# Kernel optimization log

Hardware: AMD Instinct MI355X
Metric: run time of the kernel (lower is better)

## Reference

```python
"""Hybrid decoder block: parallel RG-LRU + S5 token mixers with sigmoid-gated merge, post-LN DeepNorm residuals, squared-ReLU MLP.

Inputs: x (BATCH, SEQ, D_MODEL) float32 plus per-layer parameters stacked on a leading DEPTH axis.
Output: (BATCH, SEQ, D_MODEL).

Per layer:
  z = x @ W_in, split into [rglru_x | rglru_gate | ssm_u | gate_A | gate_B]
  y_A = (RG-LRU(conv4(rglru_x)) * gelu(rglru_gate)) @ W_A
  y_B = GLU(gelu(S5(ssm_u)))                       -> D_MODEL
  x   = LN(alpha * x + (sigmoid(gate_A) * y_A + sigmoid(gate_B) * y_B) @ W_out)
  x   = LN(alpha * x + relu(x @ W_up + b_up)^2 @ W_down + b_down)
"""
import math
import jax, jax.numpy as jnp
from jax import lax

D_MODEL = 2048
BATCH = 2
SEQ = 8192
DEPTH = 1

D_RNN = D_MODEL
RG_HEADS = 16
RG_HEAD_DIM = D_RNN // RG_HEADS
CONV_WIDTH = 4
RG_C = 8.0
D_SSM = D_MODEL // 2
SSM_GROUP = 16
SSM_GROUPS = D_SSM // SSM_GROUP
SSM_STATE = 64
D_FF = 4 * D_MODEL
D_IN = 2 * D_RNN + D_SSM + 2 * D_MODEL
LN_EPS = 1e-5


def _layernorm(x, g, b):
    xf = x.astype(jnp.float32)
    mu = jnp.mean(xf, axis=-1, keepdims=True)
    var = jnp.mean(jnp.square(xf - mu), axis=-1, keepdims=True)
    y = (xf - mu) * lax.rsqrt(var + LN_EPS)
    return (y * g.astype(jnp.float32) + b.astype(jnp.float32)).astype(x.dtype)


def _real_linear_scan(a, b):
    def combine(c1, c2):
        a1, b1 = c1
        a2, b2 = c2
        return a1 * a2, a2 * b1 + b2
    _, h = lax.associative_scan(combine, (a, b), axis=1)
    return h


def _complex_linear_scan(a_re, a_im, b_re, b_im):
    def combine(c1, c2):
        a1r, a1i, b1r, b1i = c1
        a2r, a2i, b2r, b2i = c2
        ar = a2r * a1r - a2i * a1i
        ai = a2r * a1i + a2i * a1r
        br = a2r * b1r - a2i * b1i + b2r
        bi = a2r * b1i + a2i * b1r + b2i
        return ar, ai, br, bi
    _, _, h_re, h_im = lax.associative_scan(combine, (a_re, a_im, b_re, b_im), axis=1)
    return h_re, h_im


def _causal_depthwise_conv(x, w, bias):
    c = x.shape[-1]
    y = lax.conv_general_dilated(
        x, w[:, None, :].astype(x.dtype), window_strides=(1,),
        padding=[(CONV_WIDTH - 1, 0)], dimension_numbers=("NWC", "WIO", "NWC"),
        feature_group_count=c)
    return y + bias


def _rglru_branch(xr, gate, conv_w, conv_b, wa, ba, wx, bx, lam, w_a_out):
    bsz, s, _ = xr.shape
    xc = _causal_depthwise_conv(xr, conv_w, conv_b)
    xh = xc.reshape(bsz, s, RG_HEADS, RG_HEAD_DIM)
    r = jax.nn.sigmoid(jnp.einsum("bshi,hij->bshj", xh, wa) + ba).reshape(bsz, s, D_RNN)
    i = jax.nn.sigmoid(jnp.einsum("bshi,hij->bshj", xh, wx) + bx).reshape(bsz, s, D_RNN)
    log_a = (-RG_C * r.astype(jnp.float32)) * jax.nn.softplus(-lam.astype(jnp.float32))
    a = jnp.exp(log_a)
    mult = jnp.sqrt(-jnp.expm1(2.0 * log_a))
    b = mult * (i.astype(jnp.float32) * xc.astype(jnp.float32))
    h = _real_linear_scan(a, b).astype(xr.dtype)
    return (h * jax.nn.gelu(gate)) @ w_a_out


def _s5_branch(u, a_re, a_im, log_dt, b_re, b_im, c_re, c_im, d, glu_w, glu_v):
    bsz, s, _ = u.shape
    uf = u.astype(jnp.float32).reshape(bsz, s, SSM_GROUPS, SSM_GROUP)
    dt = jnp.exp(log_dt.astype(jnp.float32))[:, None]
    lr = jnp.minimum(a_re.astype(jnp.float32), -1e-4)
    li = a_im.astype(jnp.float32)
    mag = jnp.exp(lr * dt)
    lbr = mag * jnp.cos(li * dt)
    lbi = mag * jnp.sin(li * dt)
    zr, zi = lbr - 1.0, lbi
    den = lr * lr + li * li
    fr = (zr * lr + zi * li) / den
    fi = (zi * lr - zr * li) / den
    br32, bi32 = b_re.astype(jnp.float32), b_im.astype(jnp.float32)
    bbr = fr[..., None] * br32 - fi[..., None] * bi32
    bbi = fr[..., None] * bi32 + fi[..., None] * br32
    bu_re = jnp.einsum("bsgh,gph->bsgp", uf, bbr)
    bu_im = jnp.einsum("bsgh,gph->bsgp", uf, bbi)
    shp = (1, s, SSM_GROUPS, SSM_STATE)
    h_re, h_im = _complex_linear_scan(jnp.broadcast_to(lbr, shp), jnp.broadcast_to(lbi, shp),
                                      bu_re, bu_im)
    y = (jnp.einsum("bsgp,ghp->bsgh", h_re, c_re.astype(jnp.float32))
         - jnp.einsum("bsgp,ghp->bsgh", h_im, c_im.astype(jnp.float32))
         + d.astype(jnp.float32) * uf)
    y = jax.nn.gelu(y.reshape(bsz, s, D_SSM)).astype(u.dtype)
    return (y @ glu_w) * jax.nn.sigmoid(y @ glu_v)


def setup_inputs(seed: int = 0) -> dict:
    key = jax.random.key(seed)
    ks = jax.random.split(key, 32)
    L = DEPTH
    beta = (8.0 * DEPTH) ** -0.25

    def nrm(k, shape, scale):
        return jax.random.normal(k, shape, jnp.float32) * scale

    x = nrm(ks[0], (BATCH, SEQ, D_MODEL), 1.0)
    w_in = nrm(ks[1], (L, D_MODEL, D_IN), D_MODEL ** -0.5)
    conv_w = nrm(ks[2], (L, CONV_WIDTH, D_RNN), CONV_WIDTH ** -0.5)
    conv_b = nrm(ks[3], (L, D_RNN), 0.01)
    rg_wa = nrm(ks[4], (L, RG_HEADS, RG_HEAD_DIM, RG_HEAD_DIM), RG_HEAD_DIM ** -0.5)
    rg_ba = nrm(ks[5], (L, RG_HEADS, RG_HEAD_DIM), 0.01)
    rg_wx = nrm(ks[6], (L, RG_HEADS, RG_HEAD_DIM, RG_HEAD_DIM), RG_HEAD_DIM ** -0.5)
    rg_bx = nrm(ks[7], (L, RG_HEADS, RG_HEAD_DIM), 0.01)
    a_c = jax.random.uniform(ks[8], (L, D_RNN), jnp.float32, 0.9, 0.999)
    a0 = a_c ** (1.0 / RG_C)
    rg_lambda = jnp.log(a0) - jnp.log1p(-a0)
    w_a_out = nrm(ks[9], (L, D_RNN, D_MODEL), D_RNN ** -0.5)
    n = jnp.arange(SSM_STATE, dtype=jnp.float32)
    ssm_a_re = -0.5 + nrm(ks[10], (L, SSM_GROUPS, SSM_STATE), 0.01)
    ssm_a_im = math.pi * n + nrm(ks[11], (L, SSM_GROUPS, SSM_STATE), 0.01)
    ssm_log_dt = jax.random.uniform(ks[12], (L, SSM_GROUPS), jnp.float32,
                                    math.log(1e-3), math.log(1e-1))
    ssm_b_re = nrm(ks[13], (L, SSM_GROUPS, SSM_STATE, SSM_GROUP), (2.0 * SSM_GROUP) ** -0.5)
    ssm_b_im = nrm(ks[14], (L, SSM_GROUPS, SSM_STATE, SSM_GROUP), (2.0 * SSM_GROUP) ** -0.5)
    ssm_c_re = nrm(ks[15], (L, SSM_GROUPS, SSM_GROUP, SSM_STATE), (0.5 * SSM_STATE) ** -0.5)
    ssm_c_im = nrm(ks[16], (L, SSM_GROUPS, SSM_GROUP, SSM_STATE), (0.5 * SSM_STATE) ** -0.5)
    ssm_d = nrm(ks[17], (L, SSM_GROUPS, SSM_GROUP), 1.0)
    glu_w = nrm(ks[18], (L, D_SSM, D_MODEL), D_SSM ** -0.5)
    glu_v = nrm(ks[19], (L, D_SSM, D_MODEL), D_SSM ** -0.5)
    w_out = nrm(ks[20], (L, D_MODEL, D_MODEL), beta * D_MODEL ** -0.5)
    ln1_g = 1.0 + nrm(ks[21], (L, D_MODEL), 0.02)
    ln1_b = nrm(ks[22], (L, D_MODEL), 0.02)
    mlp_w_up = nrm(ks[23], (L, D_MODEL, D_FF), beta * D_MODEL ** -0.5)
    mlp_b_up = nrm(ks[24], (L, D_FF), 0.01)
    mlp_w_down = nrm(ks[25], (L, D_FF, D_MODEL), beta * D_FF ** -0.5)
    mlp_b_down = nrm(ks[26], (L, D_MODEL), 0.01)
    ln2_g = 1.0 + nrm(ks[27], (L, D_MODEL), 0.02)
    ln2_b = nrm(ks[28], (L, D_MODEL), 0.02)
    return {"x": x, "w_in": w_in, "conv_w": conv_w, "conv_b": conv_b,
            "rg_wa": rg_wa, "rg_ba": rg_ba, "rg_wx": rg_wx, "rg_bx": rg_bx,
            "rg_lambda": rg_lambda, "w_a_out": w_a_out,
            "ssm_a_re": ssm_a_re, "ssm_a_im": ssm_a_im, "ssm_log_dt": ssm_log_dt,
            "ssm_b_re": ssm_b_re, "ssm_b_im": ssm_b_im, "ssm_c_re": ssm_c_re,
            "ssm_c_im": ssm_c_im, "ssm_d": ssm_d, "glu_w": glu_w, "glu_v": glu_v,
            "w_out": w_out, "ln1_g": ln1_g, "ln1_b": ln1_b,
            "mlp_w_up": mlp_w_up, "mlp_b_up": mlp_b_up, "mlp_w_down": mlp_w_down,
            "mlp_b_down": mlp_b_down, "ln2_g": ln2_g, "ln2_b": ln2_b}


def reference(x, w_in, conv_w, conv_b, rg_wa, rg_ba, rg_wx, rg_bx, rg_lambda, w_a_out,
              ssm_a_re, ssm_a_im, ssm_log_dt, ssm_b_re, ssm_b_im, ssm_c_re, ssm_c_im,
              ssm_d, glu_w, glu_v, w_out, ln1_g, ln1_b, mlp_w_up, mlp_b_up,
              mlp_w_down, mlp_b_down, ln2_g, ln2_b):
    alpha = (2.0 * DEPTH) ** 0.25
    splits = [D_RNN, 2 * D_RNN, 2 * D_RNN + D_SSM, 2 * D_RNN + D_SSM + D_MODEL]
    for l in range(DEPTH):
        z = x @ w_in[l]
        xr, gate_r, u_s, g_a, g_b = jnp.split(z, splits, axis=-1)
        y_a = _rglru_branch(xr, gate_r, conv_w[l], conv_b[l], rg_wa[l], rg_ba[l],
                            rg_wx[l], rg_bx[l], rg_lambda[l], w_a_out[l])
        y_b = _s5_branch(u_s, ssm_a_re[l], ssm_a_im[l], ssm_log_dt[l], ssm_b_re[l],
                         ssm_b_im[l], ssm_c_re[l], ssm_c_im[l], ssm_d[l], glu_w[l], glu_v[l])
        mix = jax.nn.sigmoid(g_a) * y_a + jax.nn.sigmoid(g_b) * y_b
        x = _layernorm(alpha * x + mix @ w_out[l], ln1_g[l], ln1_b[l])
        h = jnp.square(jax.nn.relu(x @ mlp_w_up[l] + mlp_b_up[l])) @ mlp_w_down[l] + mlp_b_down[l]
        x = _layernorm(alpha * x + h, ln2_g[l], ln2_b[l])
    return x
```

## Files before the change

### kernel.hip

```cpp
#include <hip/hip_runtime.h>
#include <hip/hip_cooperative_groups.h>
#include <cstdio>
#include <cstdint>

typedef unsigned short bf16_t;
constexpr int NB = 2, SEQ = 8192, M = NB * SEQ, D = 2048, HEADS = 16, HD = 128, DSSM = 1024, NG = 64, GS = 16, NP = 64, DFF = 8192, DIN = 9216;
constexpr int O_XR = 0, O_GR = 2048, O_U = 4096, O_GA = 5120, O_GB = 7168;
constexpr float ALPHA = 1.189207115002721f;
constexpr float LN_EPS = 1e-5f;
enum { I_X = 0, I_WIN, I_CONVW, I_CONVB, I_WA, I_BA, I_WX, I_BX, I_LAM, I_WAOUT, I_ARE, I_AIM, I_LOGDT, I_BRE, I_BIM, I_CRE, I_CIM, I_SD, I_GLUW, I_GLUV, I_WOUT,
       I_LN1G, I_LN1B, I_WUP, I_BUP, I_WDOWN, I_BDOWN, I_LN2G, I_LN2B, N_IN };

constexpr size_t MiB = 1u << 20;
constexpr size_t WS_CTL = 0;
constexpr size_t WS_S5LAM = 1 * MiB;
constexpr size_t WS_S5BBR = WS_S5LAM + 64 * 1024;
constexpr size_t WS_S5BBI = WS_S5BBR + 256 * 1024;
constexpr size_t WS_WIN = 2 * MiB;
constexpr size_t WS_WA = WS_WIN + 36 * MiB;
constexpr size_t WS_WGLU = WS_WA + 8 * MiB;
constexpr size_t WS_WOUT = WS_WGLU + 8 * MiB;
constexpr size_t WS_WUP = WS_WOUT + 8 * MiB;
constexpr size_t WS_WDOWN = WS_WUP + 32 * MiB;
constexpr size_t WS_X1B = WS_WDOWN + 32 * MiB;
constexpr size_t WS_Z = WS_X1B + 64 * MiB;
constexpr size_t WS_RGW = WS_Z + 288 * MiB;
constexpr size_t WS_END = WS_RGW + 1 * MiB;

__device__ __forceinline__ bf16_t f2bf(float f) { unsigned u = __float_as_uint(f); u += 0x7fffu + ((u >> 16) & 1u); return (bf16_t)(u >> 16); }
__device__ __forceinline__ float bf2f(bf16_t b) { return __uint_as_float(((unsigned)b) << 16); }
__device__ __forceinline__ float sigmoid_f(float x) { return 1.f / (1.f + __expf(-x)); }
__device__ __forceinline__ float gelu_tanh(float x) { const float u = 1.5957691216057308f * (x + 0.044715f * x * x * x); return x * sigmoid_f(u); }

namespace nv {
__device__ __forceinline__ int rowmap(int mode, int n) { return mode == 0 ? n : ((n >> 7) * 256 + (mode == 2 ? 128 : 0) + (n & 127)); }
__global__ void k_transpose(const float* __restrict__ W, int K, int N, bf16_t* __restrict__ Wt, int mode) {
    __shared__ float tile[32][33];
    const int n0 = blockIdx.x * 32, k0 = blockIdx.y * 32;
    for (int i = threadIdx.y; i < 32; i += 8) tile[i][threadIdx.x] = W[(size_t)(k0 + i) * N + n0 + threadIdx.x];
    __syncthreads();
    for (int i = threadIdx.y; i < 32; i += 8) { const int row = rowmap(mode, n0 + i); Wt[(size_t)row * K + k0 + threadIdx.x] = f2bf(tile[threadIdx.x][i]); }
}
__global__ void k_cvt(const float* __restrict__ x, bf16_t* __restrict__ xb, size_t n) {
    for (size_t i = (size_t)blockIdx.x * blockDim.x + threadIdx.x; i < n; i += (size_t)gridDim.x * blockDim.x) xb[i] = f2bf(x[i]);
}
__global__ void k_s5_params(const float* a_re, const float* a_im, const float* log_dt, const float* b_re, const float* b_im, float2* lam, float* bbr, float* bbi) {
    const int idx = blockIdx.x * blockDim.x + threadIdx.x; if (idx >= NG * NP) return;
    const int g = idx / NP;
    const double dt = exp((double)log_dt[g]);
    const double lr = fmin((double)a_re[idx], -1e-4), li = (double)a_im[idx];
    const double mag = exp(lr * dt), lbr = mag * cos(li * dt), lbi = mag * sin(li * dt);
    const double zr = lbr - 1.0, zi = lbi, den = lr * lr + li * li;
    const double fr = (zr * lr + zi * li) / den, fi = (zi * lr - zr * li) / den;
    lam[idx] = make_float2((float)lbr, (float)lbi);
    for (int h = 0; h < GS; ++h) { const double br = b_re[idx * GS + h], bi = b_im[idx * GS + h];
        bbr[idx * GS + h] = (float)(fr * br - fi * bi); bbi[idx * GS + h] = (float)(fr * bi + fi * br); }
}
template <class Epi> __global__ void __launch_bounds__(256) k_gemm(const bf16_t* __restrict__ A, int lda, const bf16_t* __restrict__ Bt, int ldb, int K, Epi E) {
    __shared__ float As[16][68], Bs[16][68];
    const int tid = threadIdx.x, tx = tid & 15, ty = tid >> 4, m0 = blockIdx.y * 64, n0 = blockIdx.x * 64;
    float acc[4][4];
#pragma unroll
    for (int i = 0; i < 4; ++i)
#pragma unroll
        for (int j = 0; j < 4; ++j) acc[i][j] = 0.f;
    const int lr = tid >> 2, lk = (tid & 3) * 4;
    for (int k0 = 0; k0 < K; k0 += 16) {
        const ushort4 av = *(const ushort4*)(A + (size_t)(m0 + lr) * lda + k0 + lk);
        const ushort4 bv = *(const ushort4*)(Bt + (size_t)(n0 + lr) * ldb + k0 + lk);
        As[lk + 0][lr] = bf2f(av.x); As[lk + 1][lr] = bf2f(av.y); As[lk + 2][lr] = bf2f(av.z); As[lk + 3][lr] = bf2f(av.w);
        Bs[lk + 0][lr] = bf2f(bv.x); Bs[lk + 1][lr] = bf2f(bv.y); Bs[lk + 2][lr] = bf2f(bv.z); Bs[lk + 3][lr] = bf2f(bv.w);
        __syncthreads();
#pragma unroll
        for (int k = 0; k < 16; ++k) {
            const float4 a = *(const float4*)&As[k][ty * 4], b = *(const float4*)&Bs[k][tx * 4];
            const float aa[4] = {a.x, a.y, a.z, a.w}, bb[4] = {b.x, b.y, b.z, b.w};
#pragma unroll
            for (int i = 0; i < 4; ++i)
#pragma unroll
                for (int j = 0; j < 4; ++j) acc[i][j] += aa[i] * bb[j];
        }
        __syncthreads();
    }
#pragma unroll
    for (int i = 0; i < 4; ++i)
#pragma unroll
        for (int j = 0; j < 4; ++j) E(m0 + ty * 4 + i, n0 + tx * 4 + j, acc[i][j]);
}
__global__ void __launch_bounds__(256) k_glu(const bf16_t* __restrict__ A, int lda, const bf16_t* __restrict__ Bt, int K, bf16_t* Z) {
    __shared__ float As[16][68], Bw[16][68], Bv[16][68];
    const int tid = threadIdx.x, tx = tid & 15, ty = tid >> 4, m0 = blockIdx.y * 64, n0 = blockIdx.x * 64;
    float aw[4][4], avv[4][4];
#pragma unroll
    for (int i = 0; i < 4; ++i)
#pragma unroll
        for (int j = 0; j < 4; ++j) { aw[i][j] = 0.f; avv[i][j] = 0.f; }
    const int lr = tid >> 2, lk = (tid & 3) * 4;
    const int rw = rowmap(1, n0 + lr), rv = rowmap(2, n0 + lr);
    for (int k0 = 0; k0 < K; k0 += 16) {
        const ushort4 a4 = *(const ushort4*)(A + (size_t)(m0 + lr) * lda + k0 + lk);
        const ushort4 w4 = *(const ushort4*)(Bt + (size_t)rw * K + k0 + lk);
        const ushort4 v4 = *(const ushort4*)(Bt + (size_t)rv * K + k0 + lk);
        As[lk + 0][lr] = bf2f(a4.x); As[lk + 1][lr] = bf2f(a4.y); As[lk + 2][lr] = bf2f(a4.z); As[lk + 3][lr] = bf2f(a4.w);
        Bw[lk + 0][lr] = bf2f(w4.x); Bw[lk + 1][lr] = bf2f(w4.y); Bw[lk + 2][lr] = bf2f(w4.z); Bw[lk + 3][lr] = bf2f(w4.w);
        Bv[lk + 0][lr] = bf2f(v4.x); Bv[lk + 1][lr] = bf2f(v4.y); Bv[lk + 2][lr] = bf2f(v4.z); Bv[lk + 3][lr] = bf2f(v4.w);
        __syncthreads();
#pragma unroll
        for (int k = 0; k < 16; ++k) {
            const float4 a = *(const float4*)&As[k][ty * 4], w = *(const float4*)&Bw[k][tx * 4], v = *(const float4*)&Bv[k][tx * 4];
            const float aa[4] = {a.x, a.y, a.z, a.w}, ww[4] = {w.x, w.y, w.z, w.w}, vv[4] = {v.x, v.y, v.z, v.w};
#pragma unroll
            for (int i = 0; i < 4; ++i)
#pragma unroll
                for (int j = 0; j < 4; ++j) { aw[i][j] += aa[i] * ww[j]; avv[i][j] += aa[i] * vv[j]; }
        }
        __syncthreads();
    }
#pragma unroll
    for (int i = 0; i < 4; ++i)
#pragma unroll
        for (int j = 0; j < 4; ++j) { const int row = m0 + ty * 4 + i, col = n0 + tx * 4 + j; bf16_t* p = Z + (size_t)row * DIN + O_GB + col;
            *p = f2bf(aw[i][j] * sigmoid_f(avv[i][j]) * bf2f(*p)); }
}
__global__ void __launch_bounds__(128) k_rglru(bf16_t* Z, const float* conv_w, const float* conv_b, const float* wa, const float* ba, const float* wx, const float* bx, const float* lam) {
    extern __shared__ float sm[];
    float* s_wa = sm; float* s_wx = sm + HD * HD; float* s_xc = sm + 2 * HD * HD;
    const int b = blockIdx.x / HEADS, hd = blockIdx.x % HEADS, j = threadIdx.x, ch = hd * HD + j;
    for (int i = j; i < HD * HD; i += 128) { s_wa[i] = wa[(size_t)hd * HD * HD + i]; s_wx[i] = wx[(size_t)hd * HD * HD + i]; }
    const float cw0 = conv_w[0 * D + ch], cw1 = conv_w[1 * D + ch], cw2 = conv_w[2 * D + ch], cw3 = conv_w[3 * D + ch], cb = conv_b[ch];
    const float bav = ba[ch], bxv = bx[ch];
    const float lac = -8.f * log1pf(expf(-lam[ch]));
    float x1 = 0.f, x2 = 0.f, x3 = 0.f, h = 0.f;
    __syncthreads();
    bf16_t* zr = Z + (size_t)b * SEQ * DIN;
    for (int t = 0; t < SEQ; ++t) {
        const float x0 = bf2f(zr[(size_t)t * DIN + O_XR + ch]);
        const float xc = cw0 * x3 + cw1 * x2 + cw2 * x1 + cw3 * x0 + cb;
        x3 = x2; x2 = x1; x1 = x0;
        s_xc[j] = xc;
        __syncthreads();
        float rp = bav, ip = bxv;
#pragma unroll 8
        for (int i = 0; i < HD; ++i) { const float v = s_xc[i]; rp += v * s_wa[i * HD + j]; ip += v * s_wx[i * HD + j]; }
        __syncthreads();
        const float r = sigmoid_f(rp), ig = sigmoid_f(ip);
        const float la = r * lac, a = expf(la), mult = sqrtf(-expm1f(2.f * la));
        h = a * h + mult * (ig * xc);
        bf16_t* g = zr + (size_t)t * DIN + O_GR + ch;
        *g = f2bf(h * bf2f(*g));
    }
}
__global__ void __launch_bounds__(64) k_s5(bf16_t* Z, const float2* lamb, const float* bbr, const float* bbi, const float* c_re, const float* c_im, const float* dd) {
    const int b = blockIdx.x / NG, g = blockIdx.x % NG, p = threadIdx.x;
    float br[GS], bi[GS], cr[GS], ci[GS];
#pragma unroll
    for (int h = 0; h < GS; ++h) { br[h] = bbr[(g * NP + p) * GS + h]; bi[h] = bbi[(g * NP + p) * GS + h]; cr[h] = c_re[(g * GS + h) * NP + p]; ci[h] = c_im[(g * GS + h) * NP + p]; }
    const float2 l = lamb[g * NP + p];
    const float dv = dd[g * GS + (p & 15)];
    float hr = 0.f, hi = 0.f;
    bf16_t* zr = Z + (size_t)b * SEQ * DIN + O_U + g * GS;
    for (int t = 0; t < SEQ; ++t) {
        const float ul = bf2f(zr[(size_t)t * DIN + (p & 15)]);
        float bur = 0.f, bui = 0.f;
#pragma unroll
        for (int h = 0; h < GS; ++h) { const float u = __shfl(ul, h); bur += br[h] * u; bui += bi[h] * u; }
        const float nr = l.x * hr - l.y * hi + bur, ni = l.x * hi + l.y * hr + bui; hr = nr; hi = ni;
        float yv = 0.f;
#pragma unroll
        for (int h = 0; h < GS; ++h) { float v = cr[h] * hr - ci[h] * hi;
#pragma unroll
            for (int o = 1; o < 64; o <<= 1) v += __shfl_xor(v, o);
            yv = (p == h) ? v : yv; }
        if (p < GS) zr[(size_t)t * DIN + p] = f2bf(gelu_tanh(yv + dv * ul));
    }
}
__global__ void __launch_bounds__(256) k_ln(float* X, const float* g, const float* bt, bf16_t* xb) {
    __shared__ float red[8];
    const int row = blockIdx.x, tid = threadIdx.x; float* xr = X + (size_t)row * D;
    float v[8]; float s = 0.f;
#pragma unroll
    for (int i = 0; i < 8; ++i) { v[i] = xr[tid + 256 * i]; s += v[i]; }
#pragma unroll
    for (int o = 1; o < 64; o <<= 1) s += __shfl_xor(s, o);
    if ((tid & 63) == 0) red[tid >> 6] = s;
    __syncthreads();
    const float mean = (red[0] + red[1] + red[2] + red[3]) * (1.f / D);
    float q = 0.f;
#pragma unroll
    for (int i = 0; i < 8; ++i) { v[i] -= mean; q += v[i] * v[i]; }
#pragma unroll
    for (int o = 1; o < 64; o <<= 1) q += __shfl_xor(q, o);
    if ((tid & 63) == 0) red[4 + (tid >> 6)] = q;
    __syncthreads();
    const float rstd = rsqrtf((red[4] + red[5] + red[6] + red[7]) * (1.f / D) + LN_EPS);
#pragma unroll
    for (int i = 0; i < 8; ++i) { const int c = tid + 256 * i; const float y = v[i] * rstd * g[c] + bt[c]; xr[c] = y; if (xb) xb[(size_t)row * D + c] = f2bf(y); }
}
struct EpiZ { bf16_t* Z; __device__ void operator()(int r, int c, float a) const {
    float v = a; if (c >= O_GR && c < O_U) v = gelu_tanh(a); else if (c >= O_GA) v = sigmoid_f(a); Z[(size_t)r * DIN + c] = f2bf(v); } };
struct EpiMix { bf16_t* Z; __device__ void operator()(int r, int c, float a) const {
    bf16_t* p = Z + (size_t)r * DIN + O_GA + c; *p = f2bf(bf2f(*p) * a + bf2f(Z[(size_t)r * DIN + O_GB + c])); } };
struct EpiR1 { const float* x; float* out; __device__ void operator()(int r, int c, float a) const { out[(size_t)r * D + c] = ALPHA * x[(size_t)r * D + c] + a; } };
struct EpiUp { bf16_t* H; const float* b; __device__ void operator()(int r, int c, float a) const { const float v = fmaxf(a + b[c], 0.f); H[(size_t)r * DFF + c] = f2bf(v * v); } };
struct EpiR2 { float* out; const float* b; __device__ void operator()(int r, int c, float a) const { float* p = out + (size_t)r * D + c; *p = ALPHA * (*p) + a + b[c]; } };
}

namespace pg8 {
#define PG8_LAS __attribute__((address_space(3)))
typedef short bf16x8 __attribute__((ext_vector_type(8)));
typedef float f32x4 __attribute__((ext_vector_type(4)));
typedef unsigned u32x4 __attribute__((ext_vector_type(4)));
typedef unsigned u32x2 __attribute__((ext_vector_type(2)));
constexpr int BM = 256, BK = 64, HALF = 128, HTB = HALF * BK * 2  , STAGE_BYTES = 8 * HTB, NXCD = 8, WGM = 8;
__host__ __device__ __forceinline__ int lds_byte(int r, int c) { const int st = (r >> 4) * 2 + (c >> 5), rr = r & 15, cc = c & 31, ob = rr * 64 + cc * 2; return st * 1024 + (ob ^ (((ob >> 9) & 1) << 5)); }
__host__ __device__ __forceinline__ void stage_rc(int b, int& R, int& C) { const int st = b / 1024, sb = b % 1024, swz = sb ^ (((sb >> 9) & 1) << 5); R = (st >> 1) * 16 + swz / 64; C = (st & 1) * 32 + (swz % 64) / 2; }
__host__ __device__ __forceinline__ int perm32(int rho) { const int n = rho >> 4, i = rho & 15; return 8 * (i >> 2) + 4 * n + (i & 3); }
struct Unit { int pm, pn; };
struct Gemm { const bf16_t* A; int lda; const bf16_t* Bt; int ldb; int M, N, K; };
struct StaticOrder {
    int nM, nN, nwg, G, c;
    __host__ __device__ void init(int M_, int N_, int G_, int c_) { nM = M_ / BM; nN = N_ / BM; nwg = nM * nN; G = G_; c = c_; }
    __host__ __device__ bool next(int i, Unit& u) const {
        const long L = (long)i * G + c; if (L >= nwg) return false;
        int wgid = (int)L; { const int q = nwg / NXCD, r = nwg % NXCD, xcd = wgid % NXCD, off = wgid / NXCD; wgid = (xcd < r ? xcd * (q + 1) : r * (q + 1) + (xcd - r) * q) + off; }
        const int nig = WGM * nN, gid = wgid / nig, fm = gid * WGM, gsz = (nM - fm) < WGM ? (nM - fm) : WGM;
        u.pm = fm + ((wgid % nig) % gsz); u.pn = (wgid % nig) / gsz; return true;
    }
    __device__ __forceinline__ void a_ready(const Unit&) const {}
    __device__ __forceinline__ void done(const Unit&) const {}
};
__device__ __forceinline__ unsigned cvt_pk_bf16(float lo, float hi) { unsigned r; asm volatile("v_cvt_pk_bf16_f32 %0, %1, %2" : "=v"(r) : "v"(lo), "v"(hi)); return r; }
__device__ __forceinline__ float bf_lo(unsigned w) { return __uint_as_float(w << 16); }
__device__ __forceinline__ float bf_hi(unsigned w) { return __uint_as_float(w & 0xffff0000u); }
__device__ __forceinline__ float sigm(float x) { return __builtin_amdgcn_rcpf(1.f + __expf(-x)); }
__device__ __forceinline__ float gelu_t(float x) { const float u = 1.5957691216057308f * (x + 0.044715f * x * x * x); return x * sigm(u); }

struct EpiZ {
    static constexpr bool PERM = true, AFTER_DRAIN = false, IDEMP = true;
    bf16_t* Z;
    __device__ __forceinline__ void operator()(const f32x4 (&acc)[2][2][4][2], const Unit& u, int wr, int wc, int fr, int fq) const {
        const int row0 = u.pm * BM + wr * 64 + fr, col0 = u.pn * BM + wc * 32 + 8 * fq;
        const int act = (u.pn >= 20) ? 2 : ((u.pn >= 8 && u.pn < 16) ? 1 : 0);
#pragma unroll
        for (int ai = 0; ai < 2; ++ai)
#pragma unroll
            for (int m = 0; m < 4; ++m) { bf16_t* rowp = Z + (size_t)(row0 + ai * HALF + m * 16) * DIN + col0;
#pragma unroll
                for (int bj = 0; bj < 2; ++bj) { f32x4 v0 = acc[ai][bj][m][0], v1 = acc[ai][bj][m][1];
                    if (act == 1) {
#pragma unroll
                        for (int j = 0; j < 4; ++j) { v0[j] = gelu_t(v0[j]); v1[j] = gelu_t(v1[j]); } }
                    else if (act == 2) {
#pragma unroll
                        for (int j = 0; j < 4; ++j) { v0[j] = sigm(v0[j]); v1[j] = sigm(v1[j]); } }
                    u32x4 w; w.x = cvt_pk_bf16(v0[0], v0[1]); w.y = cvt_pk_bf16(v0[2], v0[3]); w.z = cvt_pk_bf16(v1[0], v1[1]); w.w = cvt_pk_bf16(v1[2], v1[3]);
                    *(u32x4*)(rowp + bj * HALF) = w; } }
    }
};
struct EpiGlu {
    static constexpr bool PERM = true, AFTER_DRAIN = false, IDEMP = false;
    bf16_t* Z;
    __device__ __forceinline__ void operator()(const f32x4 (&acc)[2][2][4][2], const Unit& u, int wr, int wc, int fr, int fq) const {
        const int row0 = u.pm * BM + wr * 64 + fr, col0 = u.pn * HALF + wc * 32 + 8 * fq;
#pragma unroll
        for (int ai = 0; ai < 2; ++ai)
#pragma unroll
            for (int m = 0; m < 4; ++m) { bf16_t* p = Z + (size_t)(row0 + ai * HALF + m * 16) * DIN + O_GB + col0;
                const u32x4 g = *(const u32x4*)p;
                const f32x4 w0 = acc[ai][0][m][0], w1 = acc[ai][0][m][1], v0 = acc[ai][1][m][0], v1 = acc[ai][1][m][1];
                u32x4 o;
                o.x = cvt_pk_bf16(w0[0] * sigm(v0[0]) * bf_lo(g.x), w0[1] * sigm(v0[1]) * bf_hi(g.x));
                o.y = cvt_pk_bf16(w0[2] * sigm(v0[2]) * bf_lo(g.y), w0[3] * sigm(v0[3]) * bf_hi(g.y));
                o.z = cvt_pk_bf16(w1[0] * sigm(v1[0]) * bf_lo(g.z), w1[1] * sigm(v1[1]) * bf_hi(g.z));
                o.w = cvt_pk_bf16(w1[2] * sigm(v1[2]) * bf_lo(g.w), w1[3] * sigm(v1[3]) * bf_hi(g.w));
                *(u32x4*)p = o; }
    }
};
struct EpiMix {
    static constexpr bool PERM = true, AFTER_DRAIN = false, IDEMP = false;
    bf16_t* Z;
    __device__ __forceinline__ void operator()(const f32x4 (&acc)[2][2][4][2], const Unit& u, int wr, int wc, int fr, int fq) const {
        const int row0 = u.pm * BM + wr * 64 + fr, col0 = u.pn * BM + wc * 32 + 8 * fq;
#pragma unroll
        for (int ai = 0; ai < 2; ++ai)
#pragma unroll
            for (int m = 0; m < 4; ++m) { bf16_t* rowp = Z + (size_t)(row0 + ai * HALF + m * 16) * DIN + col0;
#pragma unroll
                for (int bj = 0; bj < 2; ++bj) { bf16_t* pa = rowp + O_GA + bj * HALF; const bf16_t* pb = rowp + O_GB + bj * HALF;
                    const u32x4 ga = *(const u32x4*)pa, yb = *(const u32x4*)pb; const f32x4 a0 = acc[ai][bj][m][0], a1 = acc[ai][bj][m][1];
                    u32x4 o;
                    o.x = cvt_pk_bf16(bf_lo(ga.x) * a0[0] + bf_lo(yb.x), bf_hi(ga.x) * a0[1] + bf_hi(yb.x));
                    o.y = cvt_pk_bf16(bf_lo(ga.y) * a0[2] + bf_lo(yb.y), bf_hi(ga.y) * a0[3] + bf_hi(yb.y));
                    o.z = cvt_pk_bf16(bf_lo(ga.z) * a1[0] + bf_lo(yb.z), bf_hi(ga.z) * a1[1] + bf_hi(yb.z));
                    o.w = cvt_pk_bf16(bf_lo(ga.w) * a1[2] + bf_lo(yb.w), bf_hi(ga.w) * a1[3] + bf_hi(yb.w));
                    *(u32x4*)pa = o; } }
    }
};
struct EpiR1 {
    static constexpr bool PERM = false, AFTER_DRAIN = false, IDEMP = true;
    const float* x; float* out;
    __device__ __forceinline__ void operator()(const f32x4 (&acc)[2][2][4][2], const Unit& u, int wr, int wc, int fr, int fq) const {
        const int row0 = u.pm * BM + wr * 64 + fr, col0 = u.pn * BM + wc * 32 + 4 * fq;
#pragma unroll
        for (int ai = 0; ai < 2; ++ai)
#pragma unroll
            for (int m = 0; m < 4; ++m) { const size_t off = (size_t)(row0 + ai * HALF + m * 16) * D + col0;
#pragma unroll
                for (int bj = 0; bj < 2; ++bj)
#pragma unroll
                    for (int n = 0; n < 2; ++n) { const f32x4 xv = *(const f32x4*)(x + off + bj * HALF + n * 16); *(f32x4*)(out + off + bj * HALF + n * 16) = xv * ALPHA + acc[ai][bj][m][n]; }
                asm volatile("" ::: "memory"); }
    }
};
struct EpiUp {
    static constexpr bool PERM = true, AFTER_DRAIN = false, IDEMP = true;
    bf16_t* H; const float* bias;
    __device__ __forceinline__ void operator()(const f32x4 (&acc)[2][2][4][2], const Unit& u, int wr, int wc, int fr, int fq) const {
        const int row0 = u.pm * BM + wr * 64 + fr, col0 = u.pn * BM + wc * 32 + 8 * fq;
        f32x4 bv[2][2];
#pragma unroll
        for (int bj = 0; bj < 2; ++bj)
#pragma unroll
            for (int n = 0; n < 2; ++n) bv[bj][n] = *(const f32x4*)(bias + col0 + bj * HALF + 4 * n);
#pragma unroll
        for (int ai = 0; ai < 2; ++ai)
#pragma unroll
            for (int m = 0; m < 4; ++m) { bf16_t* rowp = H + (size_t)(row0 + ai * HALF + m * 16) * DFF + col0;
#pragma unroll
                for (int bj = 0; bj < 2; ++bj) { f32x4 v0 = acc[ai][bj][m][0] + bv[bj][0], v1 = acc[ai][bj][m][1] + bv[bj][1];
#pragma unroll
                    for (int j = 0; j < 4; ++j) { v0[j] = fmaxf(v0[j], 0.f); v0[j] *= v0[j]; v1[j] = fmaxf(v1[j], 0.f); v1[j] *= v1[j]; }
                    u32x4 w; w.x = cvt_pk_bf16(v0[0], v0[1]); w.y = cvt_pk_bf16(v0[2], v0[3]); w.z = cvt_pk_bf16(v1[0], v1[1]); w.w = cvt_pk_bf16(v1[2], v1[3]);
                    *(u32x4*)(rowp + bj * HALF) = w; } }
    }
};
struct EpiR2 {
    static constexpr bool PERM = false, AFTER_DRAIN = false, IDEMP = false;
    float* out; const float* bias;
    __device__ __forceinline__ void operator()(const f32x4 (&acc)[2][2][4][2], const Unit& u, int wr, int wc, int fr, int fq) const {
        const int row0 = u.pm * BM + wr * 64 + fr, col0 = u.pn * BM + wc * 32 + 4 * fq;
        f32x4 bv[2][2];
#pragma unroll
        for (int bj = 0; bj < 2; ++bj)
#pragma unroll
            for (int n = 0; n < 2; ++n) bv[bj][n] = *(const f32x4*)(bias + col0 + bj * HALF + n * 16);
#pragma unroll
        for (int ai = 0; ai < 2; ++ai)
#pragma unroll
            for (int m = 0; m < 4; ++m) { const size_t off = (size_t)(row0 + ai * HALF + m * 16) * D + col0;
#pragma unroll
                for (int bj = 0; bj < 2; ++bj)
#pragma unroll
                    for (int n = 0; n < 2; ++n) { float* p = out + off + bj * HALF + n * 16; const f32x4 xv = *(const f32x4*)p; *(f32x4*)p = xv * ALPHA + acc[ai][bj][m][n] + bv[bj][n]; }
                asm volatile("" ::: "memory"); }
    }
};

template <class Epi, class Sched, bool ALIGN_EPI = true>
__device__ __forceinline__ void gemm_phase(PG8_LAS unsigned char* lds, const Gemm g, const Sched& S, const Epi& E) {
    const int tid = threadIdx.x, wid = __builtin_amdgcn_readfirstlane(tid >> 6), lane = tid & 63, wr = wid >> 2, wc = wid & 3, fr = lane & 15, fq = lane >> 4;
    const int K = g.K, nt = K / BK;
    unsigned voffA[2], voffB[2];
#pragma unroll
    for (int i = 0; i < 2; ++i) { int R, C; stage_rc(tid * 16 + i * 8192, R, C); const int Rb = Epi::PERM ? ((R & ~31) + perm32(R & 31)) : R;
        voffA[i] = (unsigned)(R * g.lda + C) * 2u; voffB[i] = (unsigned)(Rb * g.ldb + C) * 2u; }
    const size_t kstep = (size_t)(BK * 2);
    const size_t hstepA = (size_t)HALF * g.lda * 2, hstepB = (size_t)HALF * g.ldb * 2;
    const size_t tstepA = 2 * hstepA, tstepB = 2 * hstepB;
    const unsigned ldsw = (unsigned)wid * 1024u;
    const int aoff = lds_byte(wr * 64 + fr, fq * 8), boff = lds_byte(wc * 32 + fr, fq * 8);
#define PG8_SA(b, h) (((b) * 2 + (h)) * HTB)
#define PG8_SB(b, h) ((4 + (b) * 2 + (h)) * HTB)
#define PG8_STAGE(bufoff, gbase, voff) do { _Pragma("unroll") for (int _i = 0; _i < 2; ++_i) \
        __builtin_amdgcn_global_load_lds((const unsigned*)((const char*)(gbase) + (voff)[_i]), (PG8_LAS unsigned*)(lds + (bufoff) + ldsw + _i * 8192), 16, 0, 0); } while (0)
#define PG8_LDA(dst, b, h) do { _Pragma("unroll") for (int m = 0; m < 4; ++m) _Pragma("unroll") for (int k = 0; k < 2; ++k) dst[m][k] = *(const PG8_LAS bf16x8*)(lds + PG8_SA(b, h) + aoff + m * 2048 + k * 1024); } while (0)
#define PG8_LDB(dst, b, h) do { _Pragma("unroll") for (int n = 0; n < 2; ++n) _Pragma("unroll") for (int k = 0; k < 2; ++k) dst[n][k] = *(const PG8_LAS bf16x8*)(lds + PG8_SB(b, h) + boff + n * 2048 + k * 1024); } while (0)
#define PG8_MMA(ai, bj, At, Bt) do { __builtin_amdgcn_s_setprio(1); _Pragma("unroll") for (int m = 0; m < 4; ++m) _Pragma("unroll") for (int n = 0; n < 2; ++n) _Pragma("unroll") for (int k = 0; k < 2; ++k) \
        acc[ai][bj][m][n] = __builtin_amdgcn_mfma_f32_16x16x32_bf16(Bt[n][k], At[m][k], acc[ai][bj][m][n], 0, 0, 0); __builtin_amdgcn_s_setprio(0); } while (0)
#define PG8_WAIT_V(n) asm volatile("s_waitcnt vmcnt(" #n ")" ::: "memory")
#define PG8_WAIT_L(n) asm volatile("s_waitcnt lgkmcnt(" #n ")" ::: "memory")
#define PG8_BAR __builtin_amdgcn_s_barrier()
#define PG8_SCHED __builtin_amdgcn_sched_barrier(0)
    Unit cur, nxt; int ui = 0;
    if (!S.next(0, cur)) return;
    f32x4 acc[2][2][4][2];
#pragma unroll
    for (int a = 0; a < 2; ++a)
#pragma unroll
        for (int b = 0; b < 2; ++b)
#pragma unroll
            for (int m = 0; m < 4; ++m)
#pragma unroll
                for (int n = 0; n < 2; ++n) acc[a][b][m][n] = (f32x4){0.f, 0.f, 0.f, 0.f};
    bf16x8 At[4][2], B0[2][2], B1[2][2];
    const char* cA = (const char*)g.A + (size_t)cur.pm * tstepA; const char* cB = (const char*)g.Bt + (size_t)cur.pn * tstepB;
    S.a_ready(cur);
    PG8_STAGE(PG8_SB(0, 0), cB, voffB); PG8_STAGE(PG8_SB(0, 1), cB + hstepB, voffB); PG8_STAGE(PG8_SA(0, 0), cA, voffA); PG8_STAGE(PG8_SA(0, 1), cA + hstepA, voffA);
    if (wr == 1) PG8_BAR;
    PG8_WAIT_V(2); PG8_BAR;
    PG8_STAGE(PG8_SB(1, 0), cB + kstep, voffB); PG8_STAGE(PG8_SA(1, 0), cA + kstep, voffA); PG8_STAGE(PG8_SB(1, 1), cB + hstepB + kstep, voffB);
    PG8_WAIT_V(6); PG8_BAR;
    for (;;) {
        const bool has_next = S.next(ui + 1, nxt);
        const char* nA = has_next ? (const char*)g.A + (size_t)nxt.pm * tstepA : cA; const char* nB = has_next ? (const char*)g.Bt + (size_t)nxt.pn * tstepB : cB;
        for (int t = 0; t < nt; t += 2) {
            const bool last = (t == nt - 2);
            const char* a1 = cA + (size_t)(t + 1) * kstep;
            const char* a2 = last ? nA : cA + (size_t)(t + 2) * kstep; const char* b2 = last ? nB : cB + (size_t)(t + 2) * kstep;
            const char* a3 = a2 + kstep; const char* b3 = b2 + kstep;
            if (last && has_next) S.a_ready(nxt);
            PG8_LDB(B0, 0, 0); PG8_LDB(B1, 0, 1); PG8_SCHED; PG8_LDA(At, 0, 0); PG8_STAGE(PG8_SA(1, 1), a1 + hstepA, voffA);
            PG8_WAIT_V(8); PG8_WAIT_L(0); PG8_BAR; PG8_MMA(0, 0, At, B0); PG8_MMA(0, 1, At, B1); PG8_BAR; PG8_SCHED;
            PG8_LDA(At, 0, 1); PG8_STAGE(PG8_SB(0, 0), b2, voffB); PG8_STAGE(PG8_SB(0, 1), b2 + hstepB, voffB); PG8_STAGE(PG8_SA(0, 0), a2, voffA);
            PG8_WAIT_V(8); PG8_WAIT_L(0); PG8_BAR; PG8_MMA(1, 0, At, B0); PG8_MMA(1, 1, At, B1); PG8_BAR; PG8_SCHED;
            PG8_LDB(B0, 1, 0); PG8_LDB(B1, 1, 1); PG8_SCHED; PG8_LDA(At, 1, 0); PG8_STAGE(PG8_SA(0, 1), a2 + hstepA, voffA);
            PG8_WAIT_V(8); PG8_WAIT_L(0); PG8_BAR; PG8_MMA(0, 0, At, B0); PG8_MMA(0, 1, At, B1); PG8_BAR; PG8_SCHED;
            PG8_LDA(At, 1, 1); PG8_STAGE(PG8_SB(1, 0), b3, voffB); PG8_STAGE(PG8_SB(1, 1), b3 + hstepB, voffB); PG8_STAGE(PG8_SA(1, 0), a3, voffA);
            PG8_WAIT_V(8); PG8_WAIT_L(0); PG8_BAR; PG8_MMA(1, 0, At, B0); PG8_MMA(1, 1, At, B1); PG8_BAR; PG8_SCHED;
        }
        if constexpr (ALIGN_EPI) { if (wr == 0) PG8_BAR; }
        E(acc, cur, wr, wc, fr, fq); S.done(cur);
#if defined(MK_EPI2)
        if constexpr (Epi::IDEMP) { asm volatile("" ::: "memory"); E(acc, cur, wr, wc, fr, fq); }
#endif
        if (!has_next) break;
#pragma unroll
        for (int a = 0; a < 2; ++a)
#pragma unroll
            for (int b = 0; b < 2; ++b)
#pragma unroll
                for (int m = 0; m < 4; ++m)
#pragma unroll
                    for (int n = 0; n < 2; ++n) acc[a][b][m][n] = (f32x4){0.f, 0.f, 0.f, 0.f};
        cur = nxt; cA = nA; cB = nB; ++ui;
        if constexpr (ALIGN_EPI) { if (wr == 1) PG8_BAR; }
    }
    PG8_WAIT_V(0);
    if constexpr (!ALIGN_EPI) { if (wr == 0) PG8_BAR; }
    PG8_BAR;
#undef PG8_SA
#undef PG8_SB
#undef PG8_STAGE
#undef PG8_LDA
#undef PG8_LDB
#undef PG8_MMA
#undef PG8_WAIT_V
#undef PG8_WAIT_L
#undef PG8_BAR
#undef PG8_SCHED
}
}

namespace scan {
#define SLAS __attribute__((address_space(3)))
typedef short bf16x8 __attribute__((ext_vector_type(8)));
typedef float f32x16 __attribute__((ext_vector_type(16)));
typedef float f32x4 __attribute__((ext_vector_type(4)));
typedef unsigned u32x4 __attribute__((ext_vector_type(4)));
typedef unsigned u32x2 __attribute__((ext_vector_type(2)));
typedef __bf16 bf16x2v __attribute__((ext_vector_type(2)));
typedef float f32x2v __attribute__((ext_vector_type(2)));
#define MFMA32(a, b, c) __builtin_amdgcn_mfma_f32_32x32x16_bf16((a), (b), (c), 0, 0, 0)
__device__ __forceinline__ unsigned pk2c(float a, float b) { f32x2v f = {a, b}; bf16x2v r = __builtin_convertvector(f, bf16x2v); return __builtin_bit_cast(unsigned, r); }
__device__ __forceinline__ bf16x8 pack8(float a0, float a1, float a2, float a3, float a4, float a5, float a6, float a7) {
    u32x4 p; p.x = pk2c(a0, a1); p.y = pk2c(a2, a3); p.z = pk2c(a4, a5); p.w = pk2c(a6, a7); return __builtin_bit_cast(bf16x8, p); }
__device__ __forceinline__ int crow(int i, int hf) { return (i & 3) + 8 * (i >> 2) + 4 * hf; }
__device__ __forceinline__ float sigm(float x) { return __builtin_amdgcn_rcpf(1.f + __expf(-x)); }
__device__ __forceinline__ float gelu_t(float x) { const float u = 1.5957691216057308f * (x + 0.044715f * x * x * x); return x * sigm(u); }

constexpr int RG_NC = 32, RG_L = SEQ / RG_NC, RG_STEPS = RG_L / 16, RG_NS = NB * RG_NC;
constexpr int S5_NC = 256, S5_L = SEQ / S5_NC, S5_NS = NB * S5_NC, S5_UNITS = (S5_NS / 32) * NG;
constexpr size_t WS_RGP = WS_X1B, WS_RGS = WS_RGP + 512 * 1024, WS_RGH = WS_RGS + 512 * 1024;
constexpr size_t WS_S5S = WS_X1B + 2 * MiB, WS_S5H = WS_S5S + 16 * MiB;
static_assert(WS_S5H + 16 * MiB <= WS_Z, "scan scratch fits the X1B region");
constexpr int RG_HB_LDS = 51200;

__device__ __forceinline__ void rglru_pack_weights(const float* __restrict__ wa, const float* __restrict__ wx, bf16_t* RGW, int idx) {
    const int lane = idx & 63, ks = (idx >> 6) & 7, gate = (idx >> 9) & 1, w4 = (idx >> 10) & 3, hd = idx >> 12;
    const float* p = (gate ? wx : wa) + (size_t)hd * HD * HD + (size_t)(16 * ks + 8 * (lane >> 5)) * HD + w4 * 32 + (lane & 31);
    ((bf16x8*)RGW)[idx] = pack8(p[0], p[HD], p[2 * HD], p[3 * HD], p[4 * HD], p[5 * HD], p[6 * HD], p[7 * HD]);
}
template <bool PASS_B>
__device__ __forceinline__ void rglru_pass(SLAS unsigned char* lds, bf16_t* Z, const float* __restrict__ conv_w, const float* __restrict__ conv_b, const bf16_t* __restrict__ RGW, const float* __restrict__ ba,
                                           const float* __restrict__ bxp, const float* __restrict__ lam, float* RGP, float* RGS, const float* RGH, int bx, int G) {
    const int tid = threadIdx.x, lane = tid & 63, wave = __builtin_amdgcn_readfirstlane(tid >> 6), hb = wave >> 2, w4 = wave & 3, t4 = tid & 255;
    const int col = lane & 31, hf = lane >> 5;
    SLAS unsigned char* base = lds + hb * RG_HB_LDS;
    for (int ub = bx; ub < 256; ub += G) {
        const int unit = 2 * ub + hb, hd = unit & 15, sp = unit >> 4;
        const int cs = t4 >> 7, cch = t4 & 127, s_conv = 2 * sp + cs, chc = hd * HD + cch;
        const int cconv = s_conv % RG_NC;
        const bf16_t* zx = Z + (size_t)((s_conv / RG_NC) * SEQ + cconv * RG_L) * DIN + O_XR + chc;
        const float cw0 = conv_w[0 * D + chc], cw1 = conv_w[1 * D + chc], cw2 = conv_w[2 * D + chc], cw3 = conv_w[3 * D + chc], cb = conv_b[chc];
        float x1 = 0.f, x2 = 0.f, x3 = 0.f;
        if (cconv > 0) { x1 = bf2f(zx[-(ptrdiff_t)DIN]); x2 = bf2f(zx[-2 * (ptrdiff_t)DIN]); x3 = bf2f(zx[-3 * (ptrdiff_t)DIN]); }
        const int s_scan = 2 * sp + hf, ch = hd * HD + w4 * 32 + col;
        bf16_t* zg = Z + (size_t)((s_scan / RG_NC) * SEQ + (s_scan % RG_NC) * RG_L) * DIN + O_GR + ch;
        const float bav = ba[ch], bxv = bxp[ch], lac = -8.f * log1pf(expf(-lam[ch]));
        bf16x8 Br[8], Bi[8];
        {
            const bf16x8* wf = (const bf16x8*)RGW + (size_t)((hd * 4 + w4) * 2) * 8 * 64 + lane;
#pragma unroll
            for (int ks = 0; ks < 8; ++ks) { Br[ks] = wf[ks * 64]; Bi[ks] = wf[(8 + ks) * 64]; }
        }
        float h = PASS_B ? RGH[(size_t)s_scan * D + ch] : 0.f, P = 1.f;
        bf16_t cur[16];
#pragma unroll
        for (int k = 0; k < 16; ++k) cur[k] = zx[(size_t)k * DIN];
        for (int step = 0; step < RG_STEPS; ++step) {
            const int pb = step & 1;
            SLAS bf16_t* At = (SLAS bf16_t*)(base + pb * 8704); SLAS float* Ft = (SLAS float*)(base + 17408 + pb * 16896);
            bf16_t gg[16];
            if (PASS_B) {
#pragma unroll
                for (int i = 0; i < 16; ++i) gg[i] = zg[(size_t)(16 * step + i) * DIN];
            }
#pragma unroll
            for (int k = 0; k < 16; ++k) {
                const float x0 = bf2f(cur[k]);
                const float xc = cw0 * x3 + cw1 * x2 + cw2 * x1 + cw3 * x0 + cb;
                x3 = x2; x2 = x1; x1 = x0;
                const int row = (k & 3) + 8 * (k >> 2) + 4 * cs;
                At[row * 136 + cch] = (bf16_t)(pk2c(xc, 0.f) & 0xffffu); Ft[row * 132 + cch] = xc;
            }
            if (step + 1 < RG_STEPS) {
#pragma unroll
                for (int k = 0; k < 16; ++k) cur[k] = zx[(size_t)(16 * (step + 1) + k) * DIN];
            }
            __syncthreads();
            f32x16 accR, accI;
#pragma unroll
            for (int i = 0; i < 16; ++i) { accR[i] = 0.f; accI[i] = 0.f; }
#pragma unroll
            for (int ks = 0; ks < 8; ++ks) { const bf16x8 af = *(const SLAS bf16x8*)(At + col * 136 + 16 * ks + 8 * hf);
                accR = MFMA32(af, Br[ks], accR); accI = MFMA32(af, Bi[ks], accI); }
#pragma unroll
            for (int i = 0; i < 16; ++i) {
                const float xc = Ft[crow(i, hf) * 132 + w4 * 32 + col];
                const float r = sigm(accR[i] + bav), ig = sigm(accI[i] + bxv);
                const float la = r * lac, av = __expf(la), x = 2.f * la;
                const float m2 = -x * (1.f + x * (0.5f + x * (0.16666667f + x * (0.041666668f + x * (0.008333334f + x * 0.0013888889f)))));
                const float bb = __builtin_amdgcn_sqrtf(m2) * (ig * xc);
                h = av * h + bb;
                if (PASS_B) zg[(size_t)(16 * step + i) * DIN] = (bf16_t)(pk2c(h * bf2f(gg[i]), 0.f) & 0xffffu);
                else P *= av;
                if ((i & 3) == 3) __builtin_amdgcn_sched_barrier(0);
            }
        }
        if (!PASS_B) { RGP[(size_t)s_scan * D + ch] = P; RGS[(size_t)s_scan * D + ch] = h; }
        __syncthreads();
    }
}
__device__ __forceinline__ void rglru_carry(const float* RGP, const float* RGS, float* RGH, int idx) {
    const int b = idx / D, ch = idx % D; float H = 0.f;
#pragma unroll 8
    for (int c = 0; c < RG_NC; ++c) { const size_t o = (size_t)(b * RG_NC + c) * D + ch; RGH[o] = H; H = RGP[o] * H + RGS[o]; }
}

__device__ __forceinline__ size_t s5_idx(int g, int T, int row, int s) { return ((size_t)(g * 128 + (T >> 1) * 64 + (T & 1) * 32 + row)) * S5_NS + s; }
template <bool PASS_B>
__device__ __forceinline__ void s5_pass(bf16_t* Z, const float2* __restrict__ lamtab, const float* __restrict__ bbr, const float* __restrict__ bbi, const float* __restrict__ c_re, const float* __restrict__ c_im,
                                        const float* __restrict__ dd, float* S5S, const float* S5H, SLAS f32x2v* ltab  , int gw, int NGW, int lane) {
    const int col = lane & 31, hf = lane >> 5;
    for (int unit = gw; unit < S5_UNITS; unit += NGW) {
        const int g = unit & (NG - 1), sset = unit / NG;
        const int s = sset * 32 + col, b = s / S5_NC, c = s % S5_NC;
        bf16_t* zu = Z + ((size_t)b * SEQ + (size_t)c * S5_L) * DIN + O_U + g * GS;
        bf16x8 Ab[4];
#pragma unroll
        for (int T = 0; T < 4; ++T) { const float* src = ((T >> 1) ? bbi : bbr) + (size_t)(g * NP + 32 * (T & 1) + col) * GS + 8 * hf;
            Ab[T] = pack8(src[0], src[1], src[2], src[3], src[4], src[5], src[6], src[7]); }
        { const int e_hf = lane >> 5, e_tp = (lane >> 4) & 1, e_i = lane & 15; const float2 lv = lamtab[g * NP + 32 * e_tp + crow(e_i, e_hf)]; f32x2v lw = {lv.x, lv.y}; ltab[lane] = lw; }
        f32x16 h[4];
#pragma unroll
        for (int T = 0; T < 4; ++T)
#pragma unroll
            for (int i = 0; i < 16; ++i) h[T][i] = PASS_B ? S5H[s5_idx(g, T, crow(i, hf), s)] : 0.f;
        bf16x8 Ac[4][2], Adh, Adl;
        if (PASS_B) {
            const int hp = col & 15; const bool live = col < 16;
#pragma unroll
            for (int T = 0; T < 4; ++T)
#pragma unroll
                for (int sk = 0; sk < 2; ++sk) { float v[8];
#pragma unroll
                    for (int j = 0; j < 8; ++j) { const int p = 32 * (T & 1) + 16 * sk + 8 * (j >> 2) + 4 * hf + (j & 3);
                        const float cv = (T < 2) ? c_re[(size_t)(g * GS + hp) * NP + p] : -c_im[(size_t)(g * GS + hp) * NP + p]; v[j] = live ? cv : 0.f; }
                    Ac[T][sk] = pack8(v[0], v[1], v[2], v[3], v[4], v[5], v[6], v[7]); }
            const float dv = dd[g * GS + hp]; const float dhi = __uint_as_float(pk2c(dv, 0.f) << 16), dlo = dv - dhi;
            float vh[8], vl[8];
#pragma unroll
            for (int j = 0; j < 8; ++j) { const bool on = live && (hp == 8 * hf + j); vh[j] = on ? dhi : 0.f; vl[j] = on ? dlo : 0.f; }
            Adh = pack8(vh[0], vh[1], vh[2], vh[3], vh[4], vh[5], vh[6], vh[7]); Adl = pack8(vl[0], vl[1], vl[2], vl[3], vl[4], vl[5], vl[6], vl[7]);
        }
        bf16x8 u = *(const bf16x8*)(zu + 8 * hf);
        for (int step = 0; step < S5_L; ++step) {
            bf16x8 un = u;
            if (step + 1 < S5_L) un = *(const bf16x8*)(zu + (size_t)(step + 1) * DIN + 8 * hf);
            asm volatile("" ::: "memory");
#pragma unroll
            for (int tp = 0; tp < 2; ++tp) { f32x16 tr, ti;
#pragma unroll
                for (int i = 0; i < 16; i += 2) { const f32x4 l2 = *(const SLAS f32x4*)(ltab + (hf * 2 + tp) * 16 + i);
                    tr[i] = l2[0] * h[tp][i] - l2[1] * h[tp + 2][i]; ti[i] = l2[0] * h[tp + 2][i] + l2[1] * h[tp][i];
                    tr[i + 1] = l2[2] * h[tp][i + 1] - l2[3] * h[tp + 2][i + 1]; ti[i + 1] = l2[2] * h[tp + 2][i + 1] + l2[3] * h[tp][i + 1]; }
                h[tp] = MFMA32(Ab[tp], u, tr); h[tp + 2] = MFMA32(Ab[tp + 2], u, ti);
                __builtin_amdgcn_sched_barrier(0); }
            if (PASS_B) {
                f32x16 y;
#pragma unroll
                for (int i = 0; i < 16; ++i) y[i] = 0.f;
                y = MFMA32(Adh, u, y); y = MFMA32(Adl, u, y);
#pragma unroll
                for (int T = 0; T < 4; ++T)
#pragma unroll
                    for (int sk = 0; sk < 2; ++sk) { const bf16x8 xb = pack8(h[T][8 * sk], h[T][8 * sk + 1], h[T][8 * sk + 2], h[T][8 * sk + 3], h[T][8 * sk + 4], h[T][8 * sk + 5], h[T][8 * sk + 6], h[T][8 * sk + 7]);
                        y = MFMA32(Ac[T][sk], xb, y); }
                u32x2 o0, o1; o0.x = pk2c(gelu_t(y[0]), gelu_t(y[1])); o0.y = pk2c(gelu_t(y[2]), gelu_t(y[3])); o1.x = pk2c(gelu_t(y[4]), gelu_t(y[5])); o1.y = pk2c(gelu_t(y[6]), gelu_t(y[7]));
                bf16_t* zo = zu + (size_t)step * DIN + 4 * hf;
                *(u32x2*)zo = o0; *(u32x2*)(zo + 8) = o1;
            }
            u = un;
        }
        if (!PASS_B) {
#pragma unroll
            for (int T = 0; T < 4; ++T)
#pragma unroll
                for (int i = 0; i < 16; ++i) S5S[s5_idx(g, T, crow(i, hf), s)] = h[T][i];
        }
    }
}
__device__ __forceinline__ void s5_carry(const float2* __restrict__ lamtab, const float* S5S, float* S5H, int idx) {
    const int b = idx / (NG * NP), gp = idx % (NG * NP), g = gp / NP, p = gp % NP;
    float2 L = lamtab[gp];
#pragma unroll
    for (int k = 0; k < 5; ++k) { const float nr = L.x * L.x - L.y * L.y, ni = 2.f * L.x * L.y; L.x = nr; L.y = ni; }
    static_assert(S5_L == 32, "lambda^L by 5 squarings");
    const size_t ore = ((size_t)(g * 128 + p)) * S5_NS + (size_t)b * S5_NC, oim = ore + (size_t)64 * S5_NS;
    const f32x4* sre = (const f32x4*)(S5S + ore); const f32x4* sim = (const f32x4*)(S5S + oim);
    f32x4* hre = (f32x4*)(S5H + ore); f32x4* him = (f32x4*)(S5H + oim);
    float Hr = 0.f, Hi = 0.f;
#pragma unroll 4
    for (int c4 = 0; c4 < S5_NC / 4; ++c4) {
        const f32x4 vr = sre[c4], vi = sim[c4]; f32x4 orr, oi;
#pragma unroll
        for (int j = 0; j < 4; ++j) { orr[j] = Hr; oi[j] = Hi; const float nr = L.x * Hr - L.y * Hi + vr[j], ni = L.x * Hi + L.y * Hr + vi[j]; Hr = nr; Hi = ni; }
        hre[c4] = orr; him[c4] = oi;
    }
}
}

namespace cg = cooperative_groups;
#define LAS __attribute__((address_space(3)))
constexpr int NWAVES = 8, NTHREADS = NWAVES * 64;
constexpr int LDS_BYTES = 147456;
typedef float f32x4 __attribute__((ext_vector_type(4)));
typedef unsigned u32x4 __attribute__((ext_vector_type(4)));
typedef unsigned u32x2 __attribute__((ext_vector_type(2)));
struct Args { const float* in[N_IN]; float* out; unsigned char* ws; int ph_lo, ph_hi; };
static_assert(sizeof(Args) == (N_IN + 2) * 8 + 8, "Args has no padding");

__device__ __forceinline__ unsigned pk2(float lo, float hi) { return pg8::cvt_pk_bf16(lo, hi); }
__device__ __forceinline__ int rowmap(int mode, int n) { return mode == 0 ? n : ((n >> 7) * 256 + (mode == 2 ? 128 : 0) + (n & 127)); }
__device__ __forceinline__ void p0_transpose_item(const float* __restrict__ W, int K, int N, bf16_t* __restrict__ WT, int mode, LAS float* scr, int item, int lane) {
    const int nblk = N / 32, kb = item / nblk, nb = item % nblk, k0 = 64 * kb, n0 = 32 * nb;
#pragma unroll 8
    for (int i = 0; i < 32; ++i) { const int kk = 2 * i + (lane >> 5); scr[kk * 33 + (lane & 31)] = W[(size_t)(k0 + kk) * N + n0 + (lane & 31)]; }
    asm volatile("s_waitcnt lgkmcnt(0)" ::: "memory");
    const int c = lane & 7, rbase = rowmap(mode, n0);
#pragma unroll
    for (int j = 0; j < 4; ++j) { const int n = (lane >> 3) + 8 * j; const LAS float* s = scr + (8 * c) * 33 + n;
        u32x4 o; o.x = pk2(s[0 * 33], s[1 * 33]); o.y = pk2(s[2 * 33], s[3 * 33]); o.z = pk2(s[4 * 33], s[5 * 33]); o.w = pk2(s[6 * 33], s[7 * 33]);
        *(u32x4*)(WT + (size_t)(rbase + n) * K + k0 + 8 * c) = o; }
    asm volatile("s_waitcnt lgkmcnt(0)" ::: "memory");
}
__device__ __forceinline__ float wave_sum(float v) {
#pragma unroll
    for (int o = 1; o < 64; o <<= 1) v += __shfl_xor(v, o);
    return v;
}
__device__ __forceinline__ void ln_row(float* xrow, const float* __restrict__ g, const float* __restrict__ bt, bf16_t* orow, int lane) {
    f32x4* xr = (f32x4*)xrow + lane;
    f32x4 v[8]; float s = 0.f;
#pragma unroll
    for (int j = 0; j < 8; ++j) { v[j] = xr[64 * j]; s += (v[j].x + v[j].y) + (v[j].z + v[j].w); }
    const float mean = wave_sum(s) * (1.f / D); float s2 = 0.f;
#pragma unroll
    for (int j = 0; j < 8; ++j) { v[j] = v[j] - mean; s2 += (v[j].x * v[j].x + v[j].y * v[j].y) + (v[j].z * v[j].z + v[j].w * v[j].w); }
    const float rstd = rsqrtf(wave_sum(s2) * (1.f / D) + LN_EPS);
#pragma unroll
    for (int j = 0; j < 8; ++j) { const f32x4 gv = *((const f32x4*)g + lane + 64 * j), bv = *((const f32x4*)bt + lane + 64 * j);
        const f32x4 y = v[j] * rstd * gv + bv; xr[64 * j] = y;
        if (orow) { u32x2 w; w.x = pk2(y.x, y.y); w.y = pk2(y.z, y.w); *((u32x2*)orow + lane + 64 * j) = w; } }
}


#define XB_TMO      128
#define XB_XCNT(j)  (256  + 64 * (j))
#define XB_XSUB(j)  (1280 + 64 * (j))
#define XB_XGEN(j)  (2304 + 64 * (j))
#define XB_TOP      3328
#define XB_TOPGEN   3392
#define XCD_BAR_WORDS 3456
#define XB_SPIN_CAP (1u << 18)
__device__ __forceinline__ unsigned xb_ld(unsigned* p)              { return __hip_atomic_load(p, __ATOMIC_RELAXED, __HIP_MEMORY_SCOPE_AGENT); }
__device__ __forceinline__ unsigned xb_add(unsigned* p, unsigned v) { return __hip_atomic_fetch_add(p, v, __ATOMIC_RELAXED, __HIP_MEMORY_SCOPE_AGENT); }
__device__ __forceinline__ unsigned xb_xcc_id() { return (unsigned)__builtin_amdgcn_s_getreg((3 << 11) | 20) & 0xFu; }
#define XB_SPIN(cond, bar) do { unsigned _sp = 0; while (cond) { __builtin_amdgcn_s_sleep(1); \
    if ((++_sp & 255u) == 0u) { if (xb_ld(&(bar)[XB_TMO])) break; if (_sp > XB_SPIN_CAP) { atomicAdd(&(bar)[XB_TMO], 1u); break; } } } } while (0)
struct XcdBarrier { unsigned* bar; unsigned x; volatile LAS unsigned* st; };
__device__ __forceinline__ XcdBarrier xcd_barrier_post(unsigned* bar, volatile LAS unsigned* st) {
    XcdBarrier b; b.bar = bar; b.x = xb_xcc_id(); b.st = st;
    if (threadIdx.x == 0) (void)xb_add(&bar[XB_XCNT(b.x)], 1u);
    return b;
}
__device__ __forceinline__ void xcd_barrier_complete(unsigned* bar, unsigned x, unsigned& nloc, unsigned& nx) {
    const unsigned G = gridDim.x * gridDim.y * gridDim.z;
    unsigned sum, cnt, mine, sp = 0u;
    for (;;) {
        sum = 0u; cnt = 0u; mine = 0u;
#pragma unroll
        for (unsigned j = 0; j < 16; ++j) { const unsigned c = xb_ld(&bar[XB_XCNT(j)]); sum += c; cnt += (c > 0u) ? 1u : 0u; mine = (j == x) ? c : mine; }
        if (sum == G) break;
        __builtin_amdgcn_s_sleep(1);
        if ((++sp & 255u) == 0u) { if (xb_ld(&bar[XB_TMO])) break; if (sp > XB_SPIN_CAP) { atomicAdd(&bar[XB_TMO], 1u); break; } }
    }
    nloc = mine > 0u ? mine : 1u; nx = cnt > 0u ? cnt : 1u;
}
__device__ __forceinline__ void xcd_barrier(const XcdBarrier& b) {
    asm volatile("s_waitcnt vmcnt(0)" ::: "memory");
    __syncthreads();
    if (threadIdx.x == 0) {
        unsigned* bar = b.bar;
        __builtin_amdgcn_s_waitcnt(0);
        unsigned nloc = b.st[0], nx = b.st[1];
        if (nloc == 0u) { xcd_barrier_complete(bar, b.x, nloc, nx); b.st[0] = nloc; b.st[1] = nx; }
        const unsigned old = xb_add(&bar[XB_XSUB(b.x)], 1u);
        const unsigned gen = old / nloc;
        if (old + 1u == (gen + 1u) * nloc) {
            __builtin_amdgcn_fence(__ATOMIC_RELEASE, "agent");
            asm volatile("s_waitcnt vmcnt(0)" ::: "memory");
            const unsigned og = xb_add(&bar[XB_TOP], 1u);
            const unsigned tg = og / nx;
            if (og + 1u == (tg + 1u) * nx) xb_add(&bar[XB_TOPGEN], 1u);
            else XB_SPIN(xb_ld(&bar[XB_TOPGEN]) == tg, bar);
            __builtin_amdgcn_fence(__ATOMIC_ACQUIRE, "agent");
            xb_add(&bar[XB_XGEN(b.x)], 1u);
            asm volatile("s_waitcnt vmcnt(0)" ::: "memory");
        } else {
            XB_SPIN(xb_ld(&bar[XB_XGEN(b.x)]) == gen, bar);
            __builtin_amdgcn_fence(__ATOMIC_ACQUIRE, "agent");
            asm volatile("s_waitcnt vmcnt(0)" ::: "memory");
        }
    }
    __syncthreads();
}

__global__ void __launch_bounds__(NTHREADS, 2) mk_fwd(Args a) {
    extern __shared__ __attribute__((aligned(16))) unsigned char lds_raw[];
    LAS unsigned char* lds = (LAS unsigned char*)lds_raw;
    cg::grid_group grid = cg::this_grid();
    const int tid = threadIdx.x, lane = tid & 63, wave = __builtin_amdgcn_readfirstlane(tid >> 6);
    const int G = gridDim.x, bx = blockIdx.x;
    const int gw = bx * NWAVES + wave, NGW = G * NWAVES;
    unsigned char* ws = a.ws;
    bf16_t *Wt_in = (bf16_t*)(ws + WS_WIN), *Wt_a = (bf16_t*)(ws + WS_WA), *Wt_glu = (bf16_t*)(ws + WS_WGLU), *Wt_out = (bf16_t*)(ws + WS_WOUT), *Wt_up = (bf16_t*)(ws + WS_WUP), *Wt_down = (bf16_t*)(ws + WS_WDOWN);
    bf16_t *X1B = (bf16_t*)(ws + WS_X1B), *Z = (bf16_t*)(ws + WS_Z), *HMID = (bf16_t*)(ws + WS_Z), *XB = (bf16_t*)a.out;
    const int lo = a.ph_lo, hi = a.ph_hi;
#ifndef MK_DUP
#define MK_DUP 0
#endif
#define DUP(k) (((MK_DUP >> (k)) & 1) != 0)
#define IN(k) (lo <= (k) && (k) < hi)
    volatile LAS unsigned* MISC = (volatile LAS unsigned*)(lds + LDS_BYTES - 64);
    if (tid < 16) MISC[tid] = 0u;
    __syncthreads();
    XcdBarrier xbar = xcd_barrier_post((unsigned*)(ws + WS_CTL), MISC);
#ifndef MK_CG_SEAMS
#define MK_CG_SEAMS 0
#endif
#define SEAM(k) do { if (IN(k) && IN((k) + 1)) { if ((k) < MK_CG_SEAMS) grid.sync(); else xcd_barrier(xbar); } } while (0)

    if (IN(0)) {
        LAS float* scr = (LAS float*)(lds + wave * 16384);
        constexpr int I_IN = (D / 64) * (DIN / 32), I_A = (D / 64) * (D / 32), I_GL = (DSSM / 64) * (D / 32), I_UP = (D / 64) * (DFF / 32), I_DN = (DFF / 64) * (D / 32);
        constexpr int NITEMS = I_IN + 2 * I_A + 2 * I_GL + I_UP + I_DN;
        for (int it = gw; it < NITEMS; it += NGW) {
            int r = it;
            if (r < I_IN) { p0_transpose_item(a.in[I_WIN], D, DIN, Wt_in, 0, scr, r, lane); continue; } r -= I_IN;
            if (r < I_A) { p0_transpose_item(a.in[I_WAOUT], D, D, Wt_a, 0, scr, r, lane); continue; } r -= I_A;
            if (r < I_GL) { p0_transpose_item(a.in[I_GLUW], DSSM, D, Wt_glu, 1, scr, r, lane); continue; } r -= I_GL;
            if (r < I_GL) { p0_transpose_item(a.in[I_GLUV], DSSM, D, Wt_glu, 2, scr, r, lane); continue; } r -= I_GL;
            if (r < I_A) { p0_transpose_item(a.in[I_WOUT], D, D, Wt_out, 0, scr, r, lane); continue; } r -= I_A;
            if (r < I_UP) { p0_transpose_item(a.in[I_WUP], D, DFF, Wt_up, 0, scr, r, lane); continue; } r -= I_UP;
            p0_transpose_item(a.in[I_WDOWN], DFF, D, Wt_down, 0, scr, r, lane);
        }
        {
            const float* x = a.in[I_X]; const size_t n8 = (size_t)M * D / 8;
            for (size_t i = (size_t)bx * NTHREADS + tid; i < n8; i += (size_t)G * NTHREADS) {
                const f32x4 v0 = *((const f32x4*)x + 2 * i), v1 = *((const f32x4*)x + 2 * i + 1);
                u32x4 w; w.x = pk2(v0.x, v0.y); w.y = pk2(v0.z, v0.w); w.z = pk2(v1.x, v1.y); w.w = pk2(v1.z, v1.w);
                *((u32x4*)XB + i) = w; }
        }
        for (int idx = bx * NTHREADS + tid; idx < 16 * 4 * 2 * 8 * 64; idx += G * NTHREADS) scan::rglru_pack_weights(a.in[I_WA], a.in[I_WX], (bf16_t*)(ws + WS_RGW), idx);
        {
            const int idx = bx * NTHREADS + tid;
            if (idx < NG * NP) {
                float2* lam = (float2*)(ws + WS_S5LAM); float* bbr = (float*)(ws + WS_S5BBR); float* bbi = (float*)(ws + WS_S5BBI);
                const int g = idx / NP;
                const double dt = exp((double)a.in[I_LOGDT][g]);
                const double lr = fmin((double)a.in[I_ARE][idx], -1e-4), li = (double)a.in[I_AIM][idx];
                const double mag = exp(lr * dt), lbr = mag * cos(li * dt), lbi = mag * sin(li * dt);
                const double zr = lbr - 1.0, zi = lbi, den = lr * lr + li * li;
                const double fr = (zr * lr + zi * li) / den, fi = (zi * lr - zr * li) / den;
                lam[idx] = make_float2((float)lbr, (float)lbi);
                for (int h = 0; h < GS; ++h) { const double br = a.in[I_BRE][idx * GS + h], bi = a.in[I_BIM][idx * GS + h];
                    bbr[idx * GS + h] = (float)(fr * br - fi * bi); bbi[idx * GS + h] = (float)(fr * bi + fi * br); }
            }
        }
        __syncthreads();
    }
    SEAM(0);
    if (IN(1)) { pg8::Gemm g{XB, D, Wt_in, D, M, DIN, D}; pg8::StaticOrder S; S.init(M, DIN, G, bx); pg8::gemm_phase(lds, g, S, pg8::EpiZ{Z}); if (DUP(1)) pg8::gemm_phase(lds, g, S, pg8::EpiZ{Z}); }
    SEAM(1);
    {
        const float2* lamtab = (const float2*)(ws + WS_S5LAM); const float* bbr = (const float*)(ws + WS_S5BBR); const float* bbi = (const float*)(ws + WS_S5BBI);
        const bf16_t* RGW = (const bf16_t*)(ws + WS_RGW); float *RGP = (float*)(ws + scan::WS_RGP), *RGS = (float*)(ws + scan::WS_RGS), *RGH = (float*)(ws + scan::WS_RGH), *S5S = (float*)(ws + scan::WS_S5S), *S5H = (float*)(ws + scan::WS_S5H);
        if (IN(2)) {
            scan::rglru_pass<false>(lds, Z, a.in[I_CONVW], a.in[I_CONVB], RGW, a.in[I_BA], a.in[I_BX], a.in[I_LAM], RGP, RGS, RGH, bx, G);
            scan::s5_pass<false>(Z, lamtab, bbr, bbi, a.in[I_CRE], a.in[I_CIM], a.in[I_SD], S5S, S5H, (LAS scan::f32x2v*)(lds + 114688 + wave * 512), gw, NGW, lane);
            if (DUP(2)) { __syncthreads(); scan::rglru_pass<false>(lds, Z, a.in[I_CONVW], a.in[I_CONVB], RGW, a.in[I_BA], a.in[I_BX], a.in[I_LAM], RGP, RGS, RGH, bx, G); }
            if (DUP(12)) { scan::s5_pass<false>(Z, lamtab, bbr, bbi, a.in[I_CRE], a.in[I_CIM], a.in[I_SD], S5S, S5H, (LAS scan::f32x2v*)(lds + 114688 + wave * 512), gw, NGW, lane); }
        }
        SEAM(2);
        if (IN(3)) {
            if (tid < 48) for (int idx = bx * 48 + tid; idx < NB * NG * NP + NB * D; idx += G * 48) {
                if (idx < NB * NG * NP) scan::s5_carry(lamtab, S5S, S5H, idx); else scan::rglru_carry(RGP, RGS, RGH, idx - NB * NG * NP); }
            if (DUP(3)) { if (tid < 48) for (int idx = bx * 48 + tid; idx < NB * NG * NP + NB * D; idx += G * 48) {
                if (idx < NB * NG * NP) scan::s5_carry(lamtab, S5S, S5H, idx); else scan::rglru_carry(RGP, RGS, RGH, idx - NB * NG * NP); } }
        }
        SEAM(3);
        if (IN(4)) {
            scan::rglru_pass<true>(lds, Z, a.in[I_CONVW], a.in[I_CONVB], RGW, a.in[I_BA], a.in[I_BX], a.in[I_LAM], RGP, RGS, RGH, bx, G);
            scan::s5_pass<true>(Z, lamtab, bbr, bbi, a.in[I_CRE], a.in[I_CIM], a.in[I_SD], S5S, S5H, (LAS scan::f32x2v*)(lds + 114688 + wave * 512), gw, NGW, lane);
        }
        SEAM(4);
    }
    if (IN(5)) { pg8::Gemm g{Z + O_U, DIN, Wt_glu, DSSM, M, 2 * D, DSSM}; pg8::StaticOrder S; S.init(M, 2 * D, G, bx); pg8::gemm_phase(lds, g, S, pg8::EpiGlu{Z}); }
    SEAM(5);
    if (IN(6)) { pg8::Gemm g{Z + O_GR, DIN, Wt_a, D, M, D, D}; pg8::StaticOrder S; S.init(M, D, G, bx); pg8::gemm_phase(lds, g, S, pg8::EpiMix{Z}); }
    SEAM(6);
    if (IN(7)) { pg8::Gemm g{Z + O_GA, DIN, Wt_out, D, M, D, D}; pg8::StaticOrder S; S.init(M, D, G, bx); pg8::gemm_phase(lds, g, S, pg8::EpiR1{a.in[I_X], a.out}); if (DUP(7)) pg8::gemm_phase(lds, g, S, pg8::EpiR1{a.in[I_X], a.out}); }
    SEAM(7);
    if (IN(8)) { for (int m = gw; m < M; m += NGW) ln_row(a.out + (size_t)m * D, a.in[I_LN1G], a.in[I_LN1B], X1B + (size_t)m * D, lane); }
    SEAM(8);
    if (IN(9)) { pg8::Gemm g{X1B, D, Wt_up, D, M, DFF, D}; pg8::StaticOrder S; S.init(M, DFF, G, bx); pg8::gemm_phase(lds, g, S, pg8::EpiUp{HMID, a.in[I_BUP]}); if (DUP(9)) pg8::gemm_phase(lds, g, S, pg8::EpiUp{HMID, a.in[I_BUP]}); }
    SEAM(9);
    if (IN(10)) { pg8::Gemm g{HMID, DFF, Wt_down, DFF, M, D, DFF}; pg8::StaticOrder S; S.init(M, D, G, bx); pg8::gemm_phase(lds, g, S, pg8::EpiR2{a.out, a.in[I_BDOWN]}); }
    SEAM(10);
    if (IN(11)) { for (int m = gw; m < M; m += NGW) ln_row(a.out + (size_t)m * D, a.in[I_LN2G], a.in[I_LN2B], nullptr, lane); }
#undef IN
#undef SEAM
}

#ifndef MK_SCAN_NAIVE
#define MK_SCAN_NAIVE 0
#endif
static hipError_t launch_mk(Args& a, int lo, int hi, int grid, hipStream_t stream) {
    a.ph_lo = lo; a.ph_hi = hi; void* args[] = {&a};
    return hipLaunchCooperativeKernel((const void*)mk_fwd, dim3(grid), dim3(NTHREADS), args, LDS_BYTES, stream);
}
extern "C" void kernel_launch(void* const* d_in, const int* in_sizes, int n_in, void* d_out, int out_size, void* d_ws, size_t ws_size, hipStream_t stream) {
    static int grid = 0;
    if (grid == 0) {
        if (n_in != N_IN || out_size != M * D || ws_size < WS_END) { fprintf(stderr, "kernel_launch: unexpected shapes (n_in %d out %d ws %zu)\n", n_in, out_size, ws_size); grid = -1; return; }
        int dev = 0, cus = 0, per_cu = 0;
        if (hipGetDevice(&dev) != hipSuccess || hipDeviceGetAttribute(&cus, hipDeviceAttributeMultiprocessorCount, dev) != hipSuccess) { grid = -1; return; }
        if (hipFuncSetAttribute((const void*)mk_fwd, hipFuncAttributeMaxDynamicSharedMemorySize, LDS_BYTES) != hipSuccess) { fprintf(stderr, "kernel_launch: hipFuncSetAttribute failed\n"); grid = -1; return; }
        if (hipOccupancyMaxActiveBlocksPerMultiprocessor(&per_cu, (const void*)mk_fwd, NTHREADS, LDS_BYTES) != hipSuccess || per_cu < 1) { fprintf(stderr, "kernel_launch: occupancy query says %d\n", per_cu); grid = -1; return; }
        grid = cus;
#if MK_SCAN_NAIVE
        (void)hipFuncSetAttribute((const void*)nv::k_rglru, hipFuncAttributeMaxDynamicSharedMemorySize, (2 * HD * HD + HD) * 4);
#endif
    }
    if (grid < 0) return;
    Args a{};
    for (int i = 0; i < N_IN; ++i) a.in[i] = (const float*)d_in[i];
    a.out = (float*)d_out; a.ws = (unsigned char*)d_ws;
    hipError_t e;
    if (hipMemsetAsync((char*)d_ws + WS_CTL, 0, 16384, stream) != hipSuccess) { fprintf(stderr, "kernel_launch: memset of the barrier words failed\n"); return; }
#if MK_SCAN_NAIVE
    unsigned char* ws = (unsigned char*)d_ws; bf16_t* Z = (bf16_t*)(ws + WS_Z);
    e = launch_mk(a, 0, 2, grid, stream);
    nv::k_rglru<<<NB * HEADS, 128, (2 * HD * HD + HD) * 4, stream>>>(Z, a.in[I_CONVW], a.in[I_CONVB], a.in[I_WA], a.in[I_BA], a.in[I_WX], a.in[I_BX], a.in[I_LAM]);
    nv::k_s5<<<NB * NG, 64, 0, stream>>>(Z, (const float2*)(ws + WS_S5LAM), (const float*)(ws + WS_S5BBR), (const float*)(ws + WS_S5BBI), a.in[I_CRE], a.in[I_CIM], a.in[I_SD]);
    if (e == hipSuccess) e = launch_mk(a, 5, 12, grid, stream);
#else
    e = launch_mk(a, 0, 12, grid, stream);
#endif
    if (e != hipSuccess) fprintf(stderr, "kernel_launch: cooperative launch failed: %s (grid %d)\n", hipGetErrorString(e), grid);
}
```

Before: 2.301 ms.

## Software-pipeline RG-LRU scan pass with buffer loads, staggered half-blocks, exp2 gates

Restructures the RG-LRU scan pass into a staggered software pipeline. The two half-blocks alternate between the MFMA/conv/load work and the serial gate recurrence, with double-buffered LDS tiles for conv output, gate and h. Loads and stores of Z now use raw buffer instructions on packed channel pairs, and the conv is computed from a sliding window of 11 rows. The gate math is folded into exp2 form by pre-scaling the weights and biases with -log2e, and the polynomial sqrt is replaced by sqrt(1-a^2). Thread ids are recomputed via mbcnt to cut VGPR live ranges. The LDS footprint shrinks, which adds barrier complexity and a small precision risk.

```diff
diff --git a/kernel.hip b/kernel.hip
--- a/kernel.hip
+++ b/kernel.hip
@@ -205,6 +205,7 @@
 struct EpiR2 { float* out; const float* b; __device__ void operator()(int r, int c, float a) const { float* p = out + (size_t)r * D + c; *p = ALPHA * (*p) + a + b[c]; } };
 }
 
+__device__ __forceinline__ int fresh_tid(int wave_s) { unsigned m = ~0u; asm volatile("" : "+s"(m)); return wave_s * 64 + (int)__builtin_amdgcn_mbcnt_hi(m, __builtin_amdgcn_mbcnt_lo(m, 0u)); }
 namespace pg8 {
 #define PG8_LAS __attribute__((address_space(3)))
 typedef short bf16x8 __attribute__((ext_vector_type(8)));
@@ -357,8 +358,9 @@
 };
 
 template <class Epi, class Sched, bool ALIGN_EPI = true>
-__device__ __forceinline__ void gemm_phase(PG8_LAS unsigned char* lds, const Gemm g, const Sched& S, const Epi& E) {
-    const int tid = threadIdx.x, wid = __builtin_amdgcn_readfirstlane(tid >> 6), lane = tid & 63, wr = wid >> 2, wc = wid & 3, fr = lane & 15, fq = lane >> 4;
+__device__ __forceinline__ void gemm_phase(PG8_LAS unsigned char* lds, const Gemm g, const Sched& S, const Epi& E, int wave_s) {
+    const int tid = fresh_tid(wave_s);
+    const int wid = __builtin_amdgcn_readfirstlane(tid >> 6), lane = tid & 63, wr = wid >> 2, wc = wid & 3, fr = lane & 15, fq = lane >> 4;
     const int K = g.K, nt = K / BK;
     unsigned voffA[2], voffB[2];
 #pragma unroll
@@ -473,30 +475,40 @@
 constexpr size_t WS_RGP = WS_X1B, WS_RGS = WS_RGP + 512 * 1024, WS_RGH = WS_RGS + 512 * 1024;
 constexpr size_t WS_S5S = WS_X1B + 2 * MiB, WS_S5H = WS_S5S + 16 * MiB;
 static_assert(WS_S5H + 16 * MiB <= WS_Z, "scan scratch fits the X1B region");
-constexpr int RG_HB_LDS = 51200;
-
+
+constexpr float LOG2E = 1.4426950408889634f;
 __device__ __forceinline__ void rglru_pack_weights(const float* __restrict__ wa, const float* __restrict__ wx, bf16_t* RGW, int idx) {
     const int lane = idx & 63, ks = (idx >> 6) & 7, gate = (idx >> 9) & 1, w4 = (idx >> 10) & 3, hd = idx >> 12;
     const float* p = (gate ? wx : wa) + (size_t)hd * HD * HD + (size_t)(16 * ks + 8 * (lane >> 5)) * HD + w4 * 32 + (lane & 31);
-    ((bf16x8*)RGW)[idx] = pack8(p[0], p[HD], p[2 * HD], p[3 * HD], p[4 * HD], p[5 * HD], p[6 * HD], p[7 * HD]);
-}
+    ((bf16x8*)RGW)[idx] = pack8(-LOG2E * p[0], -LOG2E * p[HD], -LOG2E * p[2 * HD], -LOG2E * p[3 * HD], -LOG2E * p[4 * HD], -LOG2E * p[5 * HD], -LOG2E * p[6 * HD], -LOG2E * p[7 * HD]);
+}
+constexpr int RG_T_BYTES = 8704, RG_HB_LDS = 4 * RG_T_BYTES;
+constexpr unsigned ROWB = DIN * 2;
+#define RG_BARRIER() do { asm volatile("s_waitcnt lgkmcnt(0)" ::: "memory"); __builtin_amdgcn_s_barrier(); asm volatile("" ::: "memory"); } while (0)
 template <bool PASS_B>
 __device__ __forceinline__ void rglru_pass(SLAS unsigned char* lds, bf16_t* Z, const float* __restrict__ conv_w, const float* __restrict__ conv_b, const bf16_t* __restrict__ RGW, const float* __restrict__ ba,
-                                           const float* __restrict__ bxp, const float* __restrict__ lam, float* RGP, float* RGS, const float* RGH, int bx, int G) {
-    const int tid = threadIdx.x, lane = tid & 63, wave = __builtin_amdgcn_readfirstlane(tid >> 6), hb = wave >> 2, w4 = wave & 3, t4 = tid & 255;
+                                           const float* __restrict__ bxp, const float* __restrict__ lam, float* RGP, float* RGS, const float* RGH, int bx, int G, int wave_s) {
+    const int tid = fresh_tid(wave_s);
+    const int lane = tid & 63, wave = wave_s, hb = wave >> 2, w4 = wave & 3;
     const int col = lane & 31, hf = lane >> 5;
     SLAS unsigned char* base = lds + hb * RG_HB_LDS;
+#define RG_A(i) (base + (i) * RG_T_BYTES)
+#define RG_G() (base + 2 * RG_T_BYTES)
+#define RG_H() (base + 3 * RG_T_BYTES)
+    const __amdgpu_buffer_rsrc_t zr = __builtin_amdgcn_make_buffer_rsrc(Z, 0, 0x7fffffff, 0x00020000);
     for (int ub = bx; ub < 256; ub += G) {
         const int unit = 2 * ub + hb, hd = unit & 15, sp = unit >> 4;
-        const int cs = t4 >> 7, cch = t4 & 127, s_conv = 2 * sp + cs, chc = hd * HD + cch;
+        const int cs = w4 >> 1, th = w4 & 1, cp = lane, s_conv = 2 * sp + cs, chc = hd * HD + 2 * cp;
         const int cconv = s_conv % RG_NC;
-        const bf16_t* zx = Z + (size_t)((s_conv / RG_NC) * SEQ + cconv * RG_L) * DIN + O_XR + chc;
-        const float cw0 = conv_w[0 * D + chc], cw1 = conv_w[1 * D + chc], cw2 = conv_w[2 * D + chc], cw3 = conv_w[3 * D + chc], cb = conv_b[chc];
-        float x1 = 0.f, x2 = 0.f, x3 = 0.f;
-        if (cconv > 0) { x1 = bf2f(zx[-(ptrdiff_t)DIN]); x2 = bf2f(zx[-2 * (ptrdiff_t)DIN]); x3 = bf2f(zx[-3 * (ptrdiff_t)DIN]); }
+        const unsigned tok0 = (unsigned)((s_conv / RG_NC) * SEQ + cconv * RG_L);
+        const unsigned vgc = (tok0 * DIN + O_GR + chc) * 2u;
+        const unsigned vx3 = (tok0 * DIN + O_XR + chc) * 2u - (cconv > 0 ? 3u * ROWB : 0u);
+        const int radj = cconv > 0 ? 0 : -3;
+        const float2 cw0 = *(const float2*)(conv_w + 0 * D + chc), cw1 = *(const float2*)(conv_w + 1 * D + chc), cw2 = *(const float2*)(conv_w + 2 * D + chc), cw3 = *(const float2*)(conv_w + 3 * D + chc), cbv = *(const float2*)(conv_b + chc);
+        const unsigned iooff = (unsigned)(4 * cs * 272 + 4 * cp);
         const int s_scan = 2 * sp + hf, ch = hd * HD + w4 * 32 + col;
-        bf16_t* zg = Z + (size_t)((s_scan / RG_NC) * SEQ + (s_scan % RG_NC) * RG_L) * DIN + O_GR + ch;
-        const float bav = ba[ch], bxv = bxp[ch], lac = -8.f * log1pf(expf(-lam[ch]));
+        const float nba = -LOG2E * ba[ch], nbx = -LOG2E * bxp[ch], lac2 = -8.f * LOG2E * log1pf(expf(-lam[ch]));
+        const unsigned scoff = (unsigned)(4 * hf * 272 + (w4 * 32 + col) * 2);
         bf16x8 Br[8], Bi[8];
         {
             const bf16x8* wf = (const bf16x8*)RGW + (size_t)((hd * 4 + w4) * 2) * 8 * 64 + lane;
@@ -504,52 +516,67 @@
             for (int ks = 0; ks < 8; ++ks) { Br[ks] = wf[ks * 64]; Bi[ks] = wf[(8 + ks) * 64]; }
         }
         float h = PASS_B ? RGH[(size_t)s_scan * D + ch] : 0.f, P = 1.f;
-        bf16_t cur[16];
-#pragma unroll
-        for (int k = 0; k < 16; ++k) cur[k] = zx[(size_t)k * DIN];
-        for (int step = 0; step < RG_STEPS; ++step) {
-            const int pb = step & 1;
-            SLAS bf16_t* At = (SLAS bf16_t*)(base + pb * 8704); SLAS float* Ft = (SLAS float*)(base + 17408 + pb * 16896);
-            bf16_t gg[16];
-            if (PASS_B) {
-#pragma unroll
-                for (int i = 0; i < 16; ++i) gg[i] = zg[(size_t)(16 * step + i) * DIN];
+        unsigned X[11], GV[8];
+        f32x16 accR, accI;
+#define RG_TROW(k) (((k) & 3) + 8 * ((k) >> 2))
+#define RG_LOADX(st) do { _Pragma("unroll") for (int j = 0; j < 11; ++j) { const int ridx = 16 * (st) + 8 * th + j + radj; \
+            X[j] = (ridx >= 0) ? __builtin_amdgcn_raw_buffer_load_b32(zr, vx3, (unsigned)ridx * ROWB, 0) : 0u; } } while (0)
+#define RG_LOADG(st) do { _Pragma("unroll") for (int j = 0; j < 8; ++j) GV[j] = __builtin_amdgcn_raw_buffer_load_b32(zr, vgc, (unsigned)(16 * (st) + 8 * th + j) * ROWB, 0); } while (0)
+#define RG_CONV(st) do { SLAS unsigned char* At = RG_A((st) & 1) + iooff; float xl[11], xh[11]; \
+            _Pragma("unroll") for (int j = 0; j < 11; ++j) { xl[j] = __uint_as_float(X[j] << 16); xh[j] = __uint_as_float(X[j] & 0xffff0000u); } \
+            _Pragma("unroll") for (int j = 0; j < 8; ++j) { \
+                const float c0 = fmaf(cw0.x, xl[j], fmaf(cw1.x, xl[j + 1], fmaf(cw2.x, xl[j + 2], fmaf(cw3.x, xl[j + 3], cbv.x)))); \
+                const float c1 = fmaf(cw0.y, xh[j], fmaf(cw1.y, xh[j + 1], fmaf(cw2.y, xh[j + 2], fmaf(cw3.y, xh[j + 3], cbv.y)))); \
+                *(SLAS unsigned*)(At + RG_TROW(8 * th + j) * 272) = pk2c(c0, c1); } } while (0)
+#define RG_PUTG() do { SLAS unsigned char* Gt = RG_G() + iooff; _Pragma("unroll") for (int j = 0; j < 8; ++j) *(SLAS unsigned*)(Gt + RG_TROW(8 * th + j) * 272) = GV[j]; } while (0)
+#define RG_COPYOUT(st) do { const SLAS unsigned char* Ht = RG_H() + iooff; _Pragma("unroll") for (int j = 0; j < 8; ++j) \
+            __builtin_amdgcn_raw_buffer_store_b32(*(const SLAS unsigned*)(Ht + RG_TROW(8 * th + j) * 272), zr, vgc, (unsigned)(16 * (st) + 8 * th + j) * ROWB, 0); } while (0)
+#define RG_MFMA(st) do { const SLAS unsigned char* At = RG_A((st) & 1); \
+            _Pragma("unroll") for (int i = 0; i < 16; ++i) { accR[i] = nba; accI[i] = nbx; } \
+            _Pragma("unroll") for (int ks = 0; ks < 8; ++ks) { const bf16x8 af = *(const SLAS bf16x8*)(At + col * 272 + (16 * ks + 8 * hf) * 2); accR = MFMA32(af, Br[ks], accR); accI = MFMA32(af, Bi[ks], accI); } } while (0)
+#define RG_GATES(st) do { const SLAS unsigned char* Ax = RG_A((st) & 1) + scoff; const SLAS unsigned char* Gx = RG_G() + scoff; SLAS unsigned char* Hx = RG_H() + scoff; \
+            _Pragma("unroll") for (int i = 0; i < 16; ++i) { \
+                const float xc = bf2f(*(const SLAS bf16_t*)(Ax + RG_TROW(i) * 272)); \
+                const float r = __builtin_amdgcn_rcpf(1.f + __builtin_amdgcn_exp2f(accR[i])), ig = __builtin_amdgcn_rcpf(1.f + __builtin_amdgcn_exp2f(accI[i])); \
+                const float av = __builtin_amdgcn_exp2f(r * lac2); \
+                const float mult = __builtin_amdgcn_sqrtf(fmaf(-av, av, 1.f)); \
+                h = fmaf(av, h, (mult * ig) * xc); \
+                if (PASS_B) { const float gv = bf2f(*(const SLAS bf16_t*)(Gx + RG_TROW(i) * 272)); *(SLAS bf16_t*)(Hx + RG_TROW(i) * 272) = (bf16_t)(pk2c(h * gv, 0.f) & 0xffffu); } \
+                else P *= av; } } while (0)
+        RG_LOADX(0); if (PASS_B) RG_LOADG(0);
+        RG_CONV(0);
+        RG_LOADX(1);
+        RG_BARRIER();
+        for (int p = 0; p < 2 * RG_STEPS + 2; ++p) {
+            const int q = p - 1 - hb;
+            if (q >= -1 && q <= 2 * RG_STEPS - 1) {
+                if (q & 1) {
+                    const int t = (q - 1) >> 1;
+                    if (PASS_B && t >= 0) RG_COPYOUT(t);
+                    if (t + 1 < RG_STEPS) RG_MFMA(t + 1);
+                    if (t + 2 < RG_STEPS) RG_CONV(t + 2);
+                    if (PASS_B && t + 1 < RG_STEPS) RG_PUTG();
+                    if (t + 3 < RG_STEPS) RG_LOADX(t + 3);
+                    if (PASS_B && t + 2 < RG_STEPS) RG_LOADG(t + 2);
+                } else {
+                    RG_GATES(q >> 1);
+                }
             }
-#pragma unroll
-            for (int k = 0; k < 16; ++k) {
-                const float x0 = bf2f(cur[k]);
-                const float xc = cw0 * x3 + cw1 * x2 + cw2 * x1 + cw3 * x0 + cb;
-                x3 = x2; x2 = x1; x1 = x0;
-                const int row = (k & 3) + 8 * (k >> 2) + 4 * cs;
-                At[row * 136 + cch] = (bf16_t)(pk2c(xc, 0.f) & 0xffffu); Ft[row * 132 + cch] = xc;
-            }
-            if (step + 1 < RG_STEPS) {
-#pragma unroll
-                for (int k = 0; k < 16; ++k) cur[k] = zx[(size_t)(16 * (step + 1) + k) * DIN];
-            }
-            __syncthreads();
-            f32x16 accR, accI;
-#pragma unroll
-            for (int i = 0; i < 16; ++i) { accR[i] = 0.f; accI[i] = 0.f; }
-#pragma unroll
-            for (int ks = 0; ks < 8; ++ks) { const bf16x8 af = *(const SLAS bf16x8*)(At + col * 136 + 16 * ks + 8 * hf);
-                accR = MFMA32(af, Br[ks], accR); accI = MFMA32(af, Bi[ks], accI); }
-#pragma unroll
-            for (int i = 0; i < 16; ++i) {
-                const float xc = Ft[crow(i, hf) * 132 + w4 * 32 + col];
-                const float r = sigm(accR[i] + bav), ig = sigm(accI[i] + bxv);
-                const float la = r * lac, av = __expf(la), x = 2.f * la;
-                const float m2 = -x * (1.f + x * (0.5f + x * (0.16666667f + x * (0.041666668f + x * (0.008333334f + x * 0.0013888889f)))));
-                const float bb = __builtin_amdgcn_sqrtf(m2) * (ig * xc);
-                h = av * h + bb;
-                if (PASS_B) zg[(size_t)(16 * step + i) * DIN] = (bf16_t)(pk2c(h * bf2f(gg[i]), 0.f) & 0xffffu);
-                else P *= av;
-                if ((i & 3) == 3) __builtin_amdgcn_sched_barrier(0);
-            }
+            RG_BARRIER();
         }
         if (!PASS_B) { RGP[(size_t)s_scan * D + ch] = P; RGS[(size_t)s_scan * D + ch] = h; }
-        __syncthreads();
-    }
+#undef RG_TROW
+#undef RG_LOADX
+#undef RG_LOADG
+#undef RG_CONV
+#undef RG_PUTG
+#undef RG_COPYOUT
+#undef RG_MFMA
+#undef RG_GATES
+    }
+#undef RG_A
+#undef RG_G
+#undef RG_H
 }
 __device__ __forceinline__ void rglru_carry(const float* RGP, const float* RGS, float* RGH, int idx) {
     const int b = idx / D, ch = idx % D; float H = 0.f;
@@ -709,9 +736,9 @@
 #define XB_SPIN(cond, bar) do { unsigned _sp = 0; while (cond) { __builtin_amdgcn_s_sleep(1); \
     if ((++_sp & 255u) == 0u) { if (xb_ld(&(bar)[XB_TMO])) break; if (_sp > XB_SPIN_CAP) { atomicAdd(&(bar)[XB_TMO], 1u); break; } } } } while (0)
 struct XcdBarrier { unsigned* bar; unsigned x; volatile LAS unsigned* st; };
-__device__ __forceinline__ XcdBarrier xcd_barrier_post(unsigned* bar, volatile LAS unsigned* st) {
+__device__ __forceinline__ XcdBarrier xcd_barrier_post(unsigned* bar, volatile LAS unsigned* st, int wave_s) {
     XcdBarrier b; b.bar = bar; b.x = xb_xcc_id(); b.st = st;
-    if (threadIdx.x == 0) (void)xb_add(&bar[XB_XCNT(b.x)], 1u);
+    if (fresh_tid(wave_s) == 0) (void)xb_add(&bar[XB_XCNT(b.x)], 1u);
     return b;
 }
 __device__ __forceinline__ void xcd_barrier_complete(unsigned* bar, unsigned x, unsigned& nloc, unsigned& nx) {
@@ -727,10 +754,10 @@
     }
     nloc = mine > 0u ? mine : 1u; nx = cnt > 0u ? cnt : 1u;
 }
-__device__ __forceinline__ void xcd_barrier(const XcdBarrier& b) {
+__device__ __forceinline__ void xcd_barrier(const XcdBarrier& b, int wave_s) {
     asm volatile("s_waitcnt vmcnt(0)" ::: "memory");
     __syncthreads();
-    if (threadIdx.x == 0) {
+    if (fresh_tid(wave_s) == 0) {
         unsigned* bar = b.bar;
         __builtin_amdgcn_s_waitcnt(0);
         unsigned nloc = b.st[0], nx = b.st[1];
@@ -760,9 +787,10 @@
     extern __shared__ __attribute__((aligned(16))) unsigned char lds_raw[];
     LAS unsigned char* lds = (LAS unsigned char*)lds_raw;
     cg::grid_group grid = cg::this_grid();
-    const int tid = threadIdx.x, lane = tid & 63, wave = __builtin_amdgcn_readfirstlane(tid >> 6);
+    const int wave_s = __builtin_amdgcn_readfirstlane(threadIdx.x >> 6);
+#define FRESH_IDS() const int tid = fresh_tid(wave_s), lane = tid & 63, wave = wave_s, gw = bx * NWAVES + wave; (void)lane; (void)gw
     const int G = gridDim.x, bx = blockIdx.x;
-    const int gw = bx * NWAVES + wave, NGW = G * NWAVES;
+    const int NGW = G * NWAVES;
     unsigned char* ws = a.ws;
     bf16_t *Wt_in = (bf16_t*)(ws + WS_WIN), *Wt_a = (bf16_t*)(ws + WS_WA), *Wt_glu = (bf16_t*)(ws + WS_WGLU), *Wt_out = (bf16_t*)(ws + WS_WOUT), *Wt_up = (bf16_t*)(ws + WS_WUP), *Wt_down = (bf16_t*)(ws + WS_WDOWN);
     bf16_t *X1B = (bf16_t*)(ws + WS_X1B), *Z = (bf16_t*)(ws + WS_Z), *HMID = (bf16_t*)(ws + WS_Z), *XB = (bf16_t*)a.out;
@@ -773,15 +801,16 @@
 #define DUP(k) (((MK_DUP >> (k)) & 1) != 0)
 #define IN(k) (lo <= (k) && (k) < hi)
     volatile LAS unsigned* MISC = (volatile LAS unsigned*)(lds + LDS_BYTES - 64);
-    if (tid < 16) MISC[tid] = 0u;
+    { const int t0 = fresh_tid(wave_s); if (t0 < 16) MISC[t0] = 0u; }
     __syncthreads();
-    XcdBarrier xbar = xcd_barrier_post((unsigned*)(ws + WS_CTL), MISC);
+    XcdBarrier xbar = xcd_barrier_post((unsigned*)(ws + WS_CTL), MISC, wave_s);
 #ifndef MK_CG_SEAMS
 #define MK_CG_SEAMS 0
 #endif
-#define SEAM(k) do { if (IN(k) && IN((k) + 1)) { if ((k) < MK_CG_SEAMS) grid.sync(); else xcd_barrier(xbar); } } while (0)
+#define SEAM(k) do { if (IN(k) && IN((k) + 1)) { if ((k) < MK_CG_SEAMS) grid.sync(); else xcd_barrier(xbar, wave_s); } } while (0)
 
     if (IN(0)) {
+        FRESH_IDS();
         LAS float* scr = (LAS float*)(lds + wave * 16384);
         constexpr int I_IN = (D / 64) * (DIN / 32), I_A = (D / 64) * (D / 32), I_GL = (DSSM / 64) * (D / 32), I_UP = (D / 64) * (DFF / 32), I_DN = (DFF / 64) * (D / 32);
         constexpr int NITEMS = I_IN + 2 * I_A + 2 * I_GL + I_UP + I_DN;
@@ -821,19 +850,21 @@
         __syncthreads();
     }
     SEAM(0);
-    if (IN(1)) { pg8::Gemm g{XB, D, Wt_in, D, M, DIN, D}; pg8::StaticOrder S; S.init(M, DIN, G, bx); pg8::gemm_phase(lds, g, S, pg8::EpiZ{Z}); if (DUP(1)) pg8::gemm_phase(lds, g, S, pg8::EpiZ{Z}); }
+    if (IN(1)) { pg8::Gemm g{XB, D, Wt_in, D, M, DIN, D}; pg8::StaticOrder S; S.init(M, DIN, G, bx); pg8::gemm_phase(lds, g, S, pg8::EpiZ{Z}, wave_s); if (DUP(1)) pg8::gemm_phase(lds, g, S, pg8::EpiZ{Z}, wave_s); }
     SEAM(1);
     {
         const float2* lamtab = (const float2*)(ws + WS_S5LAM); const float* bbr = (const float*)(ws + WS_S5BBR); const float* bbi = (const float*)(ws + WS_S5BBI);
         const bf16_t* RGW = (const bf16_t*)(ws + WS_RGW); float *RGP = (float*)(ws + scan::WS_RGP), *RGS = (float*)(ws + scan::WS_RGS), *RGH = (float*)(ws + scan::WS_RGH), *S5S = (float*)(ws + scan::WS_S5S), *S5H = (float*)(ws + scan::WS_S5H);
         if (IN(2)) {
-            scan::rglru_pass<false>(lds, Z, a.in[I_CONVW], a.in[I_CONVB], RGW, a.in[I_BA], a.in[I_BX], a.in[I_LAM], RGP, RGS, RGH, bx, G);
-            scan::s5_pass<false>(Z, lamtab, bbr, bbi, a.in[I_CRE], a.in[I_CIM], a.in[I_SD], S5S, S5H, (LAS scan::f32x2v*)(lds + 114688 + wave * 512), gw, NGW, lane);
-            if (DUP(2)) { __syncthreads(); scan::rglru_pass<false>(lds, Z, a.in[I_CONVW], a.in[I_CONVB], RGW, a.in[I_BA], a.in[I_BX], a.in[I_LAM], RGP, RGS, RGH, bx, G); }
-            if (DUP(12)) { scan::s5_pass<false>(Z, lamtab, bbr, bbi, a.in[I_CRE], a.in[I_CIM], a.in[I_SD], S5S, S5H, (LAS scan::f32x2v*)(lds + 114688 + wave * 512), gw, NGW, lane); }
+            FRESH_IDS();
+            scan::rglru_pass<false>(lds, Z, a.in[I_CONVW], a.in[I_CONVB], RGW, a.in[I_BA], a.in[I_BX], a.in[I_LAM], RGP, RGS, RGH, bx, G, wave_s);
+            scan::s5_pass<false>(Z, lamtab, bbr, bbi, a.in[I_CRE], a.in[I_CIM], a.in[I_SD], S5S, S5H, (LAS scan::f32x2v*)(lds + 2 * scan::RG_HB_LDS + wave * 512), gw, NGW, lane);
+            if (DUP(2)) { __syncthreads(); scan::rglru_pass<false>(lds, Z, a.in[I_CONVW], a.in[I_CONVB], RGW, a.in[I_BA], a.in[I_BX], a.in[I_LAM], RGP, RGS, RGH, bx, G, wave_s); }
+            if (DUP(12)) { scan::s5_pass<false>(Z, lamtab, bbr, bbi, a.in[I_CRE], a.in[I_CIM], a.in[I_SD], S5S, S5H, (LAS scan::f32x2v*)(lds + 2 * scan::RG_HB_LDS + wave * 512), gw, NGW, lane); }
         }
         SEAM(2);
         if (IN(3)) {
+            FRESH_IDS();
             if (tid < 48) for (int idx = bx * 48 + tid; idx < NB * NG * NP + NB * D; idx += G * 48) {
                 if (idx < NB * NG * NP) scan::s5_carry(lamtab, S5S, S5H, idx); else scan::rglru_carry(RGP, RGS, RGH, idx - NB * NG * NP); }
             if (DUP(3)) { if (tid < 48) for (int idx = bx * 48 + tid; idx < NB * NG * NP + NB * D; idx += G * 48) {
@@ -841,24 +872,25 @@
         }
         SEAM(3);
         if (IN(4)) {
-            scan::rglru_pass<true>(lds, Z, a.in[I_CONVW], a.in[I_CONVB], RGW, a.in[I_BA], a.in[I_BX], a.in[I_LAM], RGP, RGS, RGH, bx, G);
-            scan::s5_pass<true>(Z, lamtab, bbr, bbi, a.in[I_CRE], a.in[I_CIM], a.in[I_SD], S5S, S5H, (LAS scan::f32x2v*)(lds + 114688 + wave * 512), gw, NGW, lane);
+            FRESH_IDS();
+            scan::rglru_pass<true>(lds, Z, a.in[I_CONVW], a.in[I_CONVB], RGW, a.in[I_BA], a.in[I_BX], a.in[I_LAM], RGP, RGS, RGH, bx, G, wave_s);
+            scan::s5_pass<true>(Z, lamtab, bbr, bbi, a.in[I_CRE], a.in[I_CIM], a.in[I_SD], S5S, S5H, (LAS scan::f32x2v*)(lds + 2 * scan::RG_HB_LDS + wave * 512), gw, NGW, lane);
         }
         SEAM(4);
     }
-    if (IN(5)) { pg8::Gemm g{Z + O_U, DIN, Wt_glu, DSSM, M, 2 * D, DSSM}; pg8::StaticOrder S; S.init(M, 2 * D, G, bx); pg8::gemm_phase(lds, g, S, pg8::EpiGlu{Z}); }
+    if (IN(5)) { pg8::Gemm g{Z + O_U, DIN, Wt_glu, DSSM, M, 2 * D, DSSM}; pg8::StaticOrder S; S.init(M, 2 * D, G, bx); pg8::gemm_phase(lds, g, S, pg8::EpiGlu{Z}, wave_s); }
     SEAM(5);
-    if (IN(6)) { pg8::Gemm g{Z + O_GR, DIN, Wt_a, D, M, D, D}; pg8::StaticOrder S; S.init(M, D, G, bx); pg8::gemm_phase(lds, g, S, pg8::EpiMix{Z}); }
+    if (IN(6)) { pg8::Gemm g{Z + O_GR, DIN, Wt_a, D, M, D, D}; pg8::StaticOrder S; S.init(M, D, G, bx); pg8::gemm_phase(lds, g, S, pg8::EpiMix{Z}, wave_s); }
     SEAM(6);
-    if (IN(7)) { pg8::Gemm g{Z + O_GA, DIN, Wt_out, D, M, D, D}; pg8::StaticOrder S; S.init(M, D, G, bx); pg8::gemm_phase(lds, g, S, pg8::EpiR1{a.in[I_X], a.out}); if (DUP(7)) pg8::gemm_phase(lds, g, S, pg8::EpiR1{a.in[I_X], a.out}); }
+    if (IN(7)) { pg8::Gemm g{Z + O_GA, DIN, Wt_out, D, M, D, D}; pg8::StaticOrder S; S.init(M, D, G, bx); pg8::gemm_phase(lds, g, S, pg8::EpiR1{a.in[I_X], a.out}, wave_s); if (DUP(7)) pg8::gemm_phase(lds, g, S, pg8::EpiR1{a.in[I_X], a.out}, wave_s); }
     SEAM(7);
-    if (IN(8)) { for (int m = gw; m < M; m += NGW) ln_row(a.out + (size_t)m * D, a.in[I_LN1G], a.in[I_LN1B], X1B + (size_t)m * D, lane); }
+    if (IN(8)) { FRESH_IDS(); for (int m = gw; m < M; m += NGW) ln_row(a.out + (size_t)m * D, a.in[I_LN1G], a.in[I_LN1B], X1B + (size_t)m * D, lane); }
     SEAM(8);
-    if (IN(9)) { pg8::Gemm g{X1B, D, Wt_up, D, M, DFF, D}; pg8::StaticOrder S; S.init(M, DFF, G, bx); pg8::gemm_phase(lds, g, S, pg8::EpiUp{HMID, a.in[I_BUP]}); if (DUP(9)) pg8::gemm_phase(lds, g, S, pg8::EpiUp{HMID, a.in[I_BUP]}); }
+    if (IN(9)) { pg8::Gemm g{X1B, D, Wt_up, D, M, DFF, D}; pg8::StaticOrder S; S.init(M, DFF, G, bx); pg8::gemm_phase(lds, g, S, pg8::EpiUp{HMID, a.in[I_BUP]}, wave_s); if (DUP(9)) pg8::gemm_phase(lds, g, S, pg8::EpiUp{HMID, a.in[I_BUP]}, wave_s); }
     SEAM(9);
-    if (IN(10)) { pg8::Gemm g{HMID, DFF, Wt_down, DFF, M, D, DFF}; pg8::StaticOrder S; S.init(M, D, G, bx); pg8::gemm_phase(lds, g, S, pg8::EpiR2{a.out, a.in[I_BDOWN]}); }
+    if (IN(10)) { pg8::Gemm g{HMID, DFF, Wt_down, DFF, M, D, DFF}; pg8::StaticOrder S; S.init(M, D, G, bx); pg8::gemm_phase(lds, g, S, pg8::EpiR2{a.out, a.in[I_BDOWN]}, wave_s); }
     SEAM(10);
-    if (IN(11)) { for (int m = gw; m < M; m += NGW) ln_row(a.out + (size_t)m * D, a.in[I_LN2G], a.in[I_LN2B], nullptr, lane); }
+    if (IN(11)) { FRESH_IDS(); for (int m = gw; m < M; m += NGW) ln_row(a.out + (size_t)m * D, a.in[I_LN2G], a.in[I_LN2B], nullptr, lane); }
 #undef IN
 #undef SEAM
 }
```

After: 2.239 ms. -2.7%, faster.
